# Kernel optimization log

Hardware: AMD Instinct MI355X
Metric: run time of the kernel (lower is better)

## Reference

```python
import math
import jax, jax.numpy as jnp
from jax import lax

D_MODEL = 1024
BATCH = 8
SEQ = 4096
DEPTH = 2

GRID_W = 64
CTX_LEN = 256
N_EVEN = (DEPTH + 1) // 2
N_ODD = DEPTH // 2
EPS = 1e-6

NA_HEADS = 8
NA_HEAD_DIM = 64
D_A = NA_HEADS * NA_HEAD_DIM
NA_WIN_H_MAX = 8
NA_WIN_W = 16
D_B = 512
CONV_WIDTH = 31
D_IN_AB = 3 * D_A + 2 * D_B
ML_HEADS = 8
ML_QK_DIM = 64
ML_V_DIM = 128
D_CQK = ML_HEADS * ML_QK_DIM
D_CV = ML_HEADS * ML_V_DIM
ML_SHORT_CONV = 5
ML_CHUNK = 128
D_IN_C = 2 * D_CQK + 2 * D_CV + 4 * ML_HEADS
ROPE_BASE = 10000.0
D_FF = ((math.ceil(8 * D_MODEL / 3) + 255) // 256) * 256


def rms_norm(x, g):
    xf = x.astype(jnp.float32)
    y = xf * lax.rsqrt(jnp.mean(xf * xf, axis=-1, keepdims=True) + EPS)
    return (y * g.astype(jnp.float32)).astype(x.dtype)


def layer_norm(x, g, b):
    xf = x.astype(jnp.float32)
    mu = jnp.mean(xf, axis=-1, keepdims=True)
    var = jnp.mean(jnp.square(xf - mu), axis=-1, keepdims=True)
    y = (xf - mu) * lax.rsqrt(var + EPS)
    return (y * g.astype(jnp.float32) + b.astype(jnp.float32)).astype(x.dtype)


def modulate(x, g, shift, scale):
    return rms_norm(x, g) * (1 + scale) + shift


def depthwise_conv(x, w, b):
    width = w.shape[0]
    pad = width // 2
    y = lax.conv_general_dilated(x, w[:, None, :].astype(x.dtype), window_strides=(1,),
                                 padding=[(pad, width - 1 - pad)],
                                 dimension_numbers=('NWC', 'WIO', 'NWC'),
                                 feature_group_count=x.shape[-1])
    return y + b


def rope_1d(xa, pos):
    nf = xa.shape[-1] // 2
    inv = ROPE_BASE ** (-jnp.arange(nf, dtype=jnp.float32) / nf)
    ang = pos.astype(jnp.float32)[:, None] * inv[None, :]
    cos = jnp.cos(ang)[None, :, None, :]
    sin = jnp.sin(ang)[None, :, None, :]
    x1 = xa[..., :nf].astype(jnp.float32)
    x2 = xa[..., nf:].astype(jnp.float32)
    return jnp.concatenate([x1 * cos - x2 * sin, x1 * sin + x2 * cos], axis=-1).astype(xa.dtype)


def axial_rope(x, row_pos, col_pos):
    half = x.shape[-1] // 2
    return jnp.concatenate([rope_1d(x[..., :half], row_pos), rope_1d(x[..., half:], col_pos)], axis=-1)


def swiglu(h, w_gate, w_up, w_down):
    return (jax.nn.silu(h @ w_gate) * (h @ w_up)) @ w_down


def neighbourhood_attention(q, k, v, k_ctx, v_ctx, rpb):
    B, T, H, dh = q.shape
    rows = T // GRID_W
    win_h = min(NA_WIN_H_MAX, rows)
    n_loc = win_h * NA_WIN_W
    qg = q.reshape(B, rows, GRID_W, H, dh)
    kg = k.reshape(B, rows, GRID_W, H, dh)
    vg = v.reshape(B, rows, GRID_W, H, dh)
    col = jnp.arange(GRID_W)
    c0 = jnp.clip(col - NA_WIN_W // 2, 0, GRID_W - NA_WIN_W)
    col_idx = c0[:, None] + jnp.arange(NA_WIN_W)[None, :]
    col_rel = col_idx - col[:, None] + (NA_WIN_W - 1)
    rpb_cols = rpb[:, :, col_rel]

    def row_block(r):
        r0 = jnp.clip(r - win_h // 2, 0, rows - win_h)
        q_r = lax.dynamic_index_in_dim(qg, r, axis=1, keepdims=False)
        k_rows = lax.dynamic_slice_in_dim(kg, r0, win_h, axis=1)
        v_rows = lax.dynamic_slice_in_dim(vg, r0, win_h, axis=1)
        k_win = k_rows[:, :, col_idx]
        v_win = v_rows[:, :, col_idx]
        s_loc = jnp.einsum('bchd,bacwhd->bhcaw', q_r, k_win).astype(jnp.float32)
        row_rel = r0 + jnp.arange(win_h) - r + (NA_WIN_H_MAX - 1)
        bias = jnp.take(rpb_cols, row_rel, axis=1).transpose(0, 2, 1, 3)
        s_loc = (s_loc + bias[None].astype(jnp.float32)).reshape(B, H, GRID_W, n_loc)
        s_ctx = jnp.einsum('bchd,bnhd->bhcn', q_r, k_ctx).astype(jnp.float32)
        p = jax.nn.softmax(jnp.concatenate([s_loc, s_ctx], axis=-1), axis=-1).astype(v.dtype)
        p_loc = p[..., :n_loc].reshape(B, H, GRID_W, win_h, NA_WIN_W)
        p_ctx = p[..., n_loc:]
        return (jnp.einsum('bhcaw,bacwhd->bchd', p_loc, v_win)
                + jnp.einsum('bhcn,bnhd->bchd', p_ctx, v_ctx))

    o = lax.map(row_block, jnp.arange(rows))
    return o.transpose(1, 0, 2, 3, 4).reshape(B, T, H * dh)


def na_conv_mixer(h_lat, h_ctx, w_in, q_g, k_g, rpb, conv_w, conv_b, ln_g, ln_b, w_out, ctx_out):
    def project(h):
        B, T, _ = h.shape
        q, k, v, u, gt = jnp.split(h @ w_in, [D_A, 2 * D_A, 3 * D_A, 3 * D_A + D_B], axis=-1)
        heads = lambda a: a.reshape(B, T, NA_HEADS, NA_HEAD_DIM)
        q = rms_norm(heads(q), q_g) * NA_HEAD_DIM ** -0.5
        k = rms_norm(heads(k), k_g)
        return q, k, heads(v), u * jax.nn.sigmoid(gt)

    def conv_module(glu):
        y = depthwise_conv(glu, conv_w, conv_b)
        return jax.nn.silu(layer_norm(y, ln_g, ln_b))

    qc, kc, vc, glu_c = project(h_ctx)
    ql, kl, vl, glu_l = project(h_lat)
    att_lat = neighbourhood_attention(ql, kl, vl, kc, vc, rpb)
    out_lat = jnp.concatenate([att_lat, conv_module(glu_l)], axis=-1) @ w_out
    out_ctx = None
    if ctx_out:
        B, N = qc.shape[:2]
        s = jnp.einsum('bnhd,bmhd->bhnm', qc, kc).astype(jnp.float32)
        p = jax.nn.softmax(s, axis=-1).astype(vc.dtype)
        att_c = jnp.einsum('bhnm,bmhd->bnhd', p, vc).reshape(B, N, D_A)
        out_ctx = jnp.concatenate([att_c, conv_module(glu_c)], axis=-1) @ w_out
    return out_lat, out_ctx


def mlstm_chunkwise(q, k, v, ig, lf, state, return_h):
    B, H, T, dk = q.shape
    L = min(ML_CHUNK, T)
    nc = T // L

    def chunks(a):
        a = a.astype(jnp.float32).reshape(a.shape[:2] + (nc, L) + a.shape[3:])
        return jnp.moveaxis(a, 2, 0)

    causal = jnp.tril(jnp.ones((L, L), dtype=bool))

    def step(carry, xs):
        S, n, m = carry
        qc, kc, vc, igc, lfc = xs
        b = jnp.cumsum(lfc, axis=-1)
        b_end = b[..., -1]
        w_end = b_end[..., None] - b + igc
        m_new = jnp.maximum(b_end + m, jnp.max(w_end, axis=-1))
        decay = jnp.exp(b_end + m - m_new)
        wk = jnp.exp(w_end - m_new[..., None])
        S_new = decay[..., None, None] * S + jnp.einsum('bhl,bhlk,bhlv->bhkv', wk, kc, vc)
        n_new = decay[..., None] * n + jnp.einsum('bhl,bhlk->bhk', wk, kc)
        if not return_h:
            return (S_new, n_new, m_new), None
        g = b + m[..., None]
        dmat = jnp.where(causal, b[..., :, None] - b[..., None, :] + igc[..., None, :], -jnp.inf)
        m_q = jnp.maximum(g, jnp.max(dmat, axis=-1))
        p = jnp.exp(dmat - m_q[..., None]) * jnp.einsum('bhik,bhjk->bhij', qc, kc)
        inter = jnp.exp(g - m_q)
        num = inter[..., None] * jnp.einsum('bhik,bhkv->bhiv', qc, S) + jnp.einsum('bhij,bhjv->bhiv', p, vc)
        den = inter * jnp.einsum('bhik,bhk->bhi', qc, n) + jnp.sum(p, axis=-1)
        h = num / jnp.maximum(jnp.abs(den), jnp.exp(-m_q))[..., None]
        return (S_new, n_new, m_new), h

    carry, h = lax.scan(step, state, (chunks(q), chunks(k), chunks(v), chunks(ig), chunks(lf)))
    if return_h:
        h = jnp.moveaxis(h, 0, 2).reshape(B, H, T, -1)
    return h, carry


def mlstm_mixer(h_lat, h_ctx, w_in, conv_w, conv_b, gate_b, norm_g, w_out, row_pos, col_pos, ctx_out):
    def project(h, use_rope):
        B, T, _ = h.shape
        qk, v, o, gates = jnp.split(h @ w_in, [2 * D_CQK, 2 * D_CQK + D_CV, 2 * D_CQK + 2 * D_CV], axis=-1)
        qk = jax.nn.silu(depthwise_conv(qk, conv_w, conv_b))
        q, k = jnp.split(qk, 2, axis=-1)
        q = q.reshape(B, T, ML_HEADS, ML_QK_DIM) * ML_QK_DIM ** -0.5
        k = k.reshape(B, T, ML_HEADS, ML_QK_DIM)
        if use_rope:
            q = axial_rope(q, row_pos, col_pos)
            k = axial_rope(k, row_pos, col_pos)
        v = v.reshape(B, T, ML_HEADS, ML_V_DIM)
        heads = lambda a: jnp.transpose(a, (0, 2, 1, 3))
        g = jnp.transpose(gates.astype(jnp.float32) + gate_b.astype(jnp.float32), (0, 2, 1))
        ig_f, ig_b, fg_f, fg_b = jnp.split(g, 4, axis=1)
        return (heads(q), heads(k), heads(v), o, ig_f, ig_b,
                jax.nn.log_sigmoid(fg_f), jax.nn.log_sigmoid(fg_b))

    rev = lambda a: jnp.flip(a, axis=2)
    qc, kc, vc, oc, igf_c, igb_c, lff_c, lfb_c = project(h_ctx, False)
    ql, kl, vl, ol, igf_l, igb_l, lff_l, lfb_l = project(h_lat, True)
    B, H = ql.shape[:2]
    zero = (jnp.zeros((B, H, ML_QK_DIM, ML_V_DIM), jnp.float32),
            jnp.zeros((B, H, ML_QK_DIM), jnp.float32),
            jnp.zeros((B, H), jnp.float32))
    hcf, st_f = mlstm_chunkwise(qc, kc, vc, igf_c, lff_c, zero, ctx_out)
    hcb, st_b = mlstm_chunkwise(rev(qc), rev(kc), rev(vc), rev(igb_c), rev(lfb_c), zero, ctx_out)
    hlf, _ = mlstm_chunkwise(ql, kl, vl, igf_l, lff_l, st_f, True)
    hlb, _ = mlstm_chunkwise(rev(ql), rev(kl), rev(vl), rev(igb_l), rev(lfb_l), st_b, True)

    def finish(h, o):
        Bh, Hh, T, dv = h.shape
        h = rms_norm(jnp.transpose(h, (0, 2, 1, 3)), norm_g.reshape(Hh, dv)).reshape(Bh, T, Hh * dv)
        return (h.astype(o.dtype) * jax.nn.sigmoid(o)) @ w_out

    out_lat = finish(hlf + rev(hlb), ol)
    out_ctx = finish(hcf + rev(hcb), oc) if ctx_out else None
    return out_lat, out_ctx


def setup_inputs(seed: int = 0) -> dict:
    key = jax.random.key(seed)
    ks = iter(jax.random.split(key, 40))
    nrm = lambda shape, s: jax.random.normal(next(ks), shape, jnp.float32) * s
    D = D_MODEL
    inp = {}
    inp['x'] = nrm((BATCH, SEQ, D), 1.0)
    inp['c'] = nrm((BATCH, D), 1.0)
    inp['ctx'] = nrm((BATCH, CTX_LEN, D), 1.0)
    inp['c_ctx'] = nrm((D,), 1.0)
    inp['ada_w'] = nrm((DEPTH, D, 6 * D), 0.5 * D ** -0.5)
    inp['ada_b'] = nrm((DEPTH, 6 * D), 0.02)
    inp['norm_mix_g'] = 1.0 + nrm((DEPTH, D), 0.02)
    inp['norm_ffn_g'] = 1.0 + nrm((DEPTH, D), 0.02)
    inp['ffn_w_gate'] = nrm((DEPTH, D, D_FF), D ** -0.5)
    inp['ffn_w_up'] = nrm((DEPTH, D, D_FF), D ** -0.5)
    inp['ffn_w_down'] = nrm((DEPTH, D_FF, D), D_FF ** -0.5)
    inp['ab_w_in'] = nrm((N_EVEN, D, D_IN_AB), D ** -0.5)
    inp['na_q_norm_g'] = 1.0 + nrm((N_EVEN, NA_HEAD_DIM), 0.02)
    inp['na_k_norm_g'] = 1.0 + nrm((N_EVEN, NA_HEAD_DIM), 0.02)
    inp['na_rpb'] = nrm((N_EVEN, NA_HEADS, 2 * NA_WIN_H_MAX - 1, 2 * NA_WIN_W - 1), 0.1)
    inp['conv_w'] = nrm((N_EVEN, CONV_WIDTH, D_B), CONV_WIDTH ** -0.5)
    inp['conv_b'] = nrm((N_EVEN, D_B), 0.02)
    inp['conv_ln_g'] = 1.0 + nrm((N_EVEN, D_B), 0.02)
    inp['conv_ln_b'] = nrm((N_EVEN, D_B), 0.02)
    inp['ab_w_out'] = nrm((N_EVEN, D_A + D_B, D), (D_A + D_B) ** -0.5)
    inp['ml_w_in'] = nrm((N_ODD, D, D_IN_C), D ** -0.5)
    inp['ml_conv_w'] = nrm((N_ODD, ML_SHORT_CONV, 2 * D_CQK), ML_SHORT_CONV ** -0.5)
    inp['ml_conv_b'] = nrm((N_ODD, 2 * D_CQK), 0.02)
    inp['ml_gate_b'] = jnp.concatenate([nrm((N_ODD, 2 * ML_HEADS), 0.1),
                                        3.0 + nrm((N_ODD, 2 * ML_HEADS), 0.5)], axis=-1)
    inp['ml_norm_g'] = 1.0 + nrm((N_ODD, D_CV), 0.02)
    inp['ml_w_out'] = nrm((N_ODD, D_CV, D), D_CV ** -0.5)
    return inp


def reference(x, c, ctx, c_ctx, ada_w, ada_b, norm_mix_g, norm_ffn_g, ffn_w_gate, ffn_w_up, ffn_w_down,
              ab_w_in, na_q_norm_g, na_k_norm_g, na_rpb, conv_w, conv_b, conv_ln_g, conv_ln_b, ab_w_out,
              ml_w_in, ml_conv_w, ml_conv_b, ml_gate_b, ml_norm_g, ml_w_out):
    T = x.shape[1]
    t = jnp.arange(T)
    row_pos = t // GRID_W
    col_pos = t % GRID_W
    s_lat = jax.nn.silu(c)
    s_ctx = jax.nn.silu(c_ctx)
    for l in range(DEPTH):
        last = l == DEPTH - 1
        j = l // 2
        mod_lat = (s_lat @ ada_w[l] + ada_b[l])[:, None, :]
        mod_ctx = s_ctx @ ada_w[l] + ada_b[l]
        sh1, sc1, g1, sh2, sc2, g2 = jnp.split(mod_lat, 6, axis=-1)
        csh1, csc1, cg1, csh2, csc2, cg2 = jnp.split(mod_ctx, 6, axis=-1)
        h_lat = modulate(x, norm_mix_g[l], sh1, sc1)
        h_ctx = modulate(ctx, norm_mix_g[l], csh1, csc1)
        if l % 2 == 0:
            out_lat, out_ctx = na_conv_mixer(h_lat, h_ctx, ab_w_in[j], na_q_norm_g[j], na_k_norm_g[j], na_rpb[j],
                                             conv_w[j], conv_b[j], conv_ln_g[j], conv_ln_b[j], ab_w_out[j],
                                             not last)
        else:
            out_lat, out_ctx = mlstm_mixer(h_lat, h_ctx, ml_w_in[j], ml_conv_w[j], ml_conv_b[j], ml_gate_b[j],
                                           ml_norm_g[j], ml_w_out[j], row_pos, col_pos, not last)
        x = x + g1 * out_lat
        x = x + g2 * swiglu(modulate(x, norm_ffn_g[l], sh2, sc2), ffn_w_gate[l], ffn_w_up[l], ffn_w_down[l])
        if not last:
            ctx = ctx + cg1 * out_ctx
            ctx = ctx + cg2 * swiglu(modulate(ctx, norm_ffn_g[l], csh2, csc2),
                                     ffn_w_gate[l], ffn_w_up[l], ffn_w_down[l])
    return x
```

## Files before the change

kernel.hip:

```cpp
#include <hip/hip_runtime.h>
#include <hip/hip_cooperative_groups.h>
#include <cstdio>
#include <cstdint>
namespace cg = cooperative_groups;
#ifndef REPMASK
#define REPMASK 0
#endif

namespace pg8 {
#define PG8_LAS __attribute__((address_space(3)))
typedef unsigned short bf16_t;
typedef short bf16x8 __attribute__((ext_vector_type(8)));
typedef float f32x4 __attribute__((ext_vector_type(4)));
typedef unsigned u32x4 __attribute__((ext_vector_type(4)));
typedef unsigned u32x2 __attribute__((ext_vector_type(2)));
constexpr int BM = 256, BK = 64, HALF = 128, HTB = HALF * BK * 2  , STAGE_BYTES = 8 * HTB, NXCD = 8, WGM = 4;

__host__ __device__ __forceinline__ int lds_byte(int r, int c) { const int st = (r >> 4) * 2 + (c >> 5), rr = r & 15, cc = c & 31, ob = rr * 64 + cc * 2; return st * 1024 + (ob ^ (((ob >> 9) & 1) << 5)); }
__host__ __device__ __forceinline__ void stage_rc(int b, int& R, int& C) { const int st = b / 1024, sb = b % 1024, swz = sb ^ (((sb >> 9) & 1) << 5); R = (st >> 1) * 16 + swz / 64; C = (st & 1) * 32 + (swz % 64) / 2; }
__host__ __device__ __forceinline__ int perm32(int rho) { const int n = rho >> 4, i = rho & 15; return 8 * (i >> 2) + 4 * n + (i & 3); }

struct Unit { int pm, pn; };
struct Gemm { const bf16_t* A; const bf16_t* Bt; int M, N, K; };

struct StaticOrder {
    int nM, nN, nwg, G, c;
    __host__ __device__ void init(int M, int N, int G_, int c_) { nM = M / BM; nN = N / BM; nwg = nM * nN; G = G_; c = c_; }
    __host__ __device__ bool next(int i, Unit& u) const {
        const long L = (long)i * G + c; if (L >= nwg) return false;
        int wgid = (int)L; { const int q = nwg / NXCD, r = nwg % NXCD, xcd = wgid % NXCD, off = wgid / NXCD; wgid = (xcd < r ? xcd * (q + 1) : r * (q + 1) + (xcd - r) * q) + off; }
        const int nig = WGM * nN, gid = wgid / nig, fm = gid * WGM, gsz = (nM - fm) < WGM ? (nM - fm) : WGM;
        u.pm = fm + ((wgid % nig) % gsz); u.pn = (wgid % nig) / gsz; return true;
    }
    __device__ __forceinline__ void a_ready(const Unit&) const {}
    __device__ __forceinline__ void done(const Unit&) const {}
};


struct OneUnit { int pm, pn, valid;
    __device__ __forceinline__ bool next(int i, Unit& u) const { if (i != 0 || !valid) return false; u.pm = pm; u.pn = pn; return true; }
    __device__ __forceinline__ void a_ready(const Unit&) const {}
    __device__ __forceinline__ void done(const Unit&) const {} };
struct XcdPanels { int x, j, nb, P, PL, pm0, pmx, nN;
    __device__ __forceinline__ bool next(int i, Unit& u) const {
        const int t = i * nb + j; if (j < 0 || t >= P * nN) return false;
        int grp = t / (2 * nN), r = t - grp * 2 * nN; const int gsz = (P - 2 * grp) >= 2 ? 2 : 1;
        const int idx = 2 * grp + (gsz == 2 ? (r & 1) : 0); u.pn = gsz == 2 ? (r >> 1) : r;
        u.pm = idx < PL ? pm0 + x * PL + idx : pmx + x; return true; }
    __device__ __forceinline__ void a_ready(const Unit&) const {}
    __device__ __forceinline__ void done(const Unit&) const {} };

__device__ __forceinline__ unsigned cvt_pk_bf16(float lo, float hi) { unsigned r; asm volatile("v_cvt_pk_bf16_f32 %0, %1, %2" : "=v"(r) : "v"(lo), "v"(hi)); return r; }
__device__ __forceinline__ u32x4 pack8(const f32x4 v0, const f32x4 v1) { u32x4 w; w.x = cvt_pk_bf16(v0[0], v0[1]); w.y = cvt_pk_bf16(v0[2], v0[3]); w.z = cvt_pk_bf16(v1[0], v1[1]); w.w = cvt_pk_bf16(v1[2], v1[3]); return w; }
__device__ __forceinline__ float fast_sigmoid(float x) { return __builtin_amdgcn_rcpf(1.0f + __expf(-x)); }

struct EpiStore {
    static constexpr bool PERM = true, AFTER_DRAIN = false;
    bf16_t* O; int ldc;
    __device__ __forceinline__ void operator()(const f32x4 (&acc)[2][2][4][2], const Unit& u, int wr, int wc, int fr, int fq) const {
        const int row0 = u.pm * BM + wr * 64 + fr, col0 = u.pn * BM + wc * 32 + 8 * fq;
#pragma unroll
        for (int ai = 0; ai < 2; ++ai)
#pragma unroll
            for (int m = 0; m < 4; ++m) { bf16_t* rowp = O + (size_t)(row0 + ai * HALF + m * 16) * ldc + col0;
#pragma unroll
                for (int bj = 0; bj < 2; ++bj) *(u32x4*)(rowp + bj * HALF) = pack8(acc[ai][bj][m][0], acc[ai][bj][m][1]); }
    }
};
struct EpiStoreGLU {
    static constexpr bool PERM = true, AFTER_DRAIN = false;
    bf16_t* O; int ldc;
    __device__ __forceinline__ void operator()(const f32x4 (&acc)[2][2][4][2], const Unit& u, int wr, int wc, int fr, int fq) const {
        const int row0 = u.pm * BM + wr * 64 + fr;
        if (u.pn < 6) {
            const int col0 = u.pn * BM + wc * 32 + 8 * fq;
#pragma unroll
            for (int ai = 0; ai < 2; ++ai)
#pragma unroll
                for (int m = 0; m < 4; ++m) { bf16_t* rowp = O + (size_t)(row0 + ai * HALF + m * 16) * ldc + col0;
#pragma unroll
                    for (int bj = 0; bj < 2; ++bj) *(u32x4*)(rowp + bj * HALF) = pack8(acc[ai][bj][m][0], acc[ai][bj][m][1]); }
        } else {
            const int col0 = 1536 + (u.pn - 6) * HALF + wc * 32 + 8 * fq;
#pragma unroll
            for (int ai = 0; ai < 2; ++ai)
#pragma unroll
                for (int m = 0; m < 4; ++m) { f32x4 o[2];
#pragma unroll
                    for (int n = 0; n < 2; ++n)
#pragma unroll
                        for (int e = 0; e < 4; ++e) o[n][e] = acc[ai][0][m][n][e] * fast_sigmoid(acc[ai][1][m][n][e]);
                    *(u32x4*)(O + (size_t)(row0 + ai * HALF + m * 16) * ldc + col0) = pack8(o[0], o[1]); }
        }
    }
};
struct EpiResid {
    static constexpr bool PERM = true, AFTER_DRAIN = false;
    const bf16_t* res_lat; const bf16_t* res_ctx; const float* rgm; float* out; const float* gate;
    __device__ __forceinline__ void operator()(const f32x4 (&acc)[2][2][4][2], const Unit& u, int wr, int wc, int fr, int fq) const {
        const int base = u.pm * BM; const int bb = base < 32768 ? (base >> 12) : 8; const bf16_t* res = base < 32768 ? res_lat : res_ctx;
        const int row0 = base + wr * 64 + fr, col0 = u.pn * BM + wc * 32 + 8 * fq;
        f32x4 gv[2][2], rgv[2][2];
#pragma unroll
        for (int bj = 0; bj < 2; ++bj)
#pragma unroll
            for (int n = 0; n < 2; ++n) { gv[bj][n] = *(const f32x4*)(gate + (size_t)bb * 6144 + col0 + bj * HALF + 4 * n); rgv[bj][n] = *(const f32x4*)(rgm + (size_t)bb * 1024 + col0 + bj * HALF + 4 * n); }
#pragma unroll
        for (int ai = 0; ai < 2; ++ai)
#pragma unroll
            for (int m = 0; m < 4; ++m) { const size_t ro = (size_t)(row0 + ai * HALF + m * 16) * 1024 + col0;
#pragma unroll
                for (int bj = 0; bj < 2; ++bj)
#pragma unroll
                    for (int n = 0; n < 2; ++n) { const size_t ix = ro + bj * HALF + 4 * n; const u32x2 rw = *(const u32x2*)(res + ix);
                        const f32x4 r = {__builtin_bit_cast(float, rw.x << 16), __builtin_bit_cast(float, rw.x & 0xffff0000u), __builtin_bit_cast(float, rw.y << 16), __builtin_bit_cast(float, rw.y & 0xffff0000u)};
                        *(f32x4*)(out + ix) = r * rgv[bj][n] + gv[bj][n] * acc[ai][bj][m][n]; } }
    }
};
struct EpiSwiGLU {
    static constexpr bool PERM = true, AFTER_DRAIN = false;
    bf16_t* O; int ldc;
    __device__ __forceinline__ void operator()(const f32x4 (&acc)[2][2][4][2], const Unit& u, int wr, int wc, int fr, int fq) const {
        const int row0 = u.pm * BM + wr * 64 + fr, col0 = u.pn * HALF + wc * 32 + 8 * fq;
#pragma unroll
        for (int ai = 0; ai < 2; ++ai)
#pragma unroll
            for (int m = 0; m < 4; ++m) {
                f32x4 o[2];
#pragma unroll
                for (int n = 0; n < 2; ++n)
#pragma unroll
                    for (int e = 0; e < 4; ++e) { const float g = acc[ai][0][m][n][e], up = acc[ai][1][m][n][e]; o[n][e] = g * fast_sigmoid(g) * up; }
                *(u32x4*)(O + (size_t)(row0 + ai * HALF + m * 16) * ldc + col0) = pack8(o[0], o[1]);
            }
    }
};
struct EpiMlIn {
    static constexpr bool PERM = true, AFTER_DRAIN = false;
    bf16_t* O; float* gates; const float* gate_b;
    __device__ __forceinline__ void operator()(const f32x4 (&acc)[2][2][4][2], const Unit& u, int wr, int wc, int fr, int fq) const {
        const int row0 = u.pm * BM + wr * 64 + fr;
        if (u.pn < 12) {
            const int col0 = u.pn * BM + wc * 32 + 8 * fq;
#pragma unroll
            for (int ai = 0; ai < 2; ++ai)
#pragma unroll
                for (int m = 0; m < 4; ++m) { bf16_t* rowp = O + (size_t)(row0 + ai * HALF + m * 16) * 3072 + col0;
#pragma unroll
                    for (int bj = 0; bj < 2; ++bj) *(u32x4*)(rowp + bj * HALF) = pack8(acc[ai][bj][m][0], acc[ai][bj][m][1]); }
        } else if (wc == 0) {
            const int col0 = 8 * fq;
#pragma unroll
            for (int ai = 0; ai < 2; ++ai)
#pragma unroll
                for (int m = 0; m < 4; ++m)
#pragma unroll
                    for (int n = 0; n < 2; ++n) { f32x4 v = acc[ai][0][m][n] + *(const f32x4*)(gate_b + col0 + 4 * n);
                        if (col0 >= 16) {
#pragma unroll
                            for (int e = 0; e < 4; ++e) { const float x = v[e]; v[e] = fminf(x, 0.f) - log1pf(__expf(-fabsf(x))); } }
                        *(f32x4*)(gates + (size_t)(row0 + ai * HALF + m * 16) * 32 + col0 + 4 * n) = v; }
        }
    }
};


template <bool RES_SCALED> struct EpiResid2 {
    static constexpr bool PERM = true, AFTER_DRAIN = false;
    const void* res_lat; const void* res_ctx; const float* rgm; const float* gate; const float* gm; bf16_t* A2; float* rss;
    __device__ __forceinline__ void operator()(const f32x4 (&acc)[2][2][4][2], const Unit& u, int wr, int wc, int fr, int fq) const {
        const int base = u.pm * BM; const int bb = base < 32768 ? (base >> 12) : 8; const void* res = base < 32768 ? res_lat : res_ctx;
        const int row0 = base + wr * 64 + fr, col0 = u.pn * BM + wc * 32 + 8 * fq;
        f32x4 gv[2][2], gmv[2][2], rgv[2][2];
#pragma unroll
        for (int bj = 0; bj < 2; ++bj)
#pragma unroll
            for (int n = 0; n < 2; ++n) { gv[bj][n] = *(const f32x4*)(gate + (size_t)bb * 6144 + col0 + bj * HALF + 4 * n); gmv[bj][n] = *(const f32x4*)(gm + (size_t)bb * 1024 + col0 + bj * HALF + 4 * n);
                if constexpr (RES_SCALED) rgv[bj][n] = *(const f32x4*)(rgm + (size_t)bb * 1024 + col0 + bj * HALF + 4 * n); else rgv[bj][n] = (f32x4){1.f, 1.f, 1.f, 1.f}; }
#pragma unroll
        for (int ai = 0; ai < 2; ++ai)
#pragma unroll
            for (int m = 0; m < 4; ++m) { const int row = row0 + ai * HALF + m * 16; const size_t ro = (size_t)row * 1024 + col0; float ss = 0.f;
#pragma unroll
                for (int bj = 0; bj < 2; ++bj) { f32x4 r[2];
                    if constexpr (RES_SCALED) { const u32x4 rw = *(const u32x4*)((const bf16_t*)res + ro + bj * HALF);
                        r[0] = (f32x4){__builtin_bit_cast(float, rw.x << 16), __builtin_bit_cast(float, rw.x & 0xffff0000u), __builtin_bit_cast(float, rw.y << 16), __builtin_bit_cast(float, rw.y & 0xffff0000u)} * rgv[bj][0];
                        r[1] = (f32x4){__builtin_bit_cast(float, rw.z << 16), __builtin_bit_cast(float, rw.z & 0xffff0000u), __builtin_bit_cast(float, rw.w << 16), __builtin_bit_cast(float, rw.w & 0xffff0000u)} * rgv[bj][1]; }
                    else { r[0] = *(const f32x4*)((const float*)res + ro + bj * HALF); r[1] = *(const f32x4*)((const float*)res + ro + bj * HALF + 4); }
                    f32x4 o[2];
#pragma unroll
                    for (int n = 0; n < 2; ++n) { o[n] = r[n] + gv[bj][n] * acc[ai][bj][m][n]; ss += (o[n][0] * o[n][0] + o[n][1] * o[n][1]) + (o[n][2] * o[n][2] + o[n][3] * o[n][3]); }
                    *(u32x4*)(A2 + ro + bj * HALF) = pack8(o[0] * gmv[bj][0], o[1] * gmv[bj][1]); }
                ss += __shfl_xor(ss, 16); ss += __shfl_xor(ss, 32);
                if (fq == 0) (void)__hip_atomic_fetch_add(rss + row, ss, __ATOMIC_RELAXED, __HIP_MEMORY_SCOPE_AGENT); }
    }
};
struct EpiSwiGLU2 {
    static constexpr bool PERM = true, AFTER_DRAIN = false;
    bf16_t* O; int ldc; const float* rss; const float* shw; int ldn;
    __device__ __forceinline__ void operator()(const f32x4 (&acc)[2][2][4][2], const Unit& u, int wr, int wc, int fr, int fq) const {
        const int base = u.pm * BM; const int bb = base < 32768 ? (base >> 12) : 8;
        const int row0 = base + wr * 64 + fr, col0 = u.pn * HALF + wc * 32 + 8 * fq, bcol0 = u.pn * BM + wc * 32 + 8 * fq;
        f32x4 sg[2], su[2];
#pragma unroll
        for (int n = 0; n < 2; ++n) { sg[n] = *(const f32x4*)(shw + (size_t)bb * ldn + bcol0 + 4 * n); su[n] = *(const f32x4*)(shw + (size_t)bb * ldn + bcol0 + HALF + 4 * n); }
#pragma unroll
        for (int ai = 0; ai < 2; ++ai)
#pragma unroll
            for (int m = 0; m < 4; ++m) { const int row = row0 + ai * HALF + m * 16; const float rstd = rsqrtf(rss[row] * (1.f / 1024.f) + 1e-6f);
                f32x4 o[2];
#pragma unroll
                for (int n = 0; n < 2; ++n)
#pragma unroll
                    for (int e = 0; e < 4; ++e) { const float g = acc[ai][0][m][n][e] * rstd + sg[n][e], up = acc[ai][1][m][n][e] * rstd + su[n][e]; o[n][e] = g * fast_sigmoid(g) * up; }
                *(u32x4*)(O + (size_t)row * ldc + col0) = pack8(o[0], o[1]);
            }
    }
};
struct EpiMlIn2 {
    static constexpr bool PERM = true, AFTER_DRAIN = false;
    bf16_t* O; float* gates; const float* gate_b; const float* rss; const float* shw;
    __device__ __forceinline__ void operator()(const f32x4 (&acc)[2][2][4][2], const Unit& u, int wr, int wc, int fr, int fq) const {
        const int base = u.pm * BM; const int bb = base < 32768 ? (base >> 12) : 8;
        const int row0 = base + wr * 64 + fr;
        if (u.pn < 12) {
            const int col0 = u.pn * BM + wc * 32 + 8 * fq;
            f32x4 sv[2][2];
#pragma unroll
            for (int bj = 0; bj < 2; ++bj)
#pragma unroll
                for (int n = 0; n < 2; ++n) sv[bj][n] = *(const f32x4*)(shw + (size_t)bb * 3328 + col0 + bj * HALF + 4 * n);
#pragma unroll
            for (int ai = 0; ai < 2; ++ai)
#pragma unroll
                for (int m = 0; m < 4; ++m) { const int row = row0 + ai * HALF + m * 16; const float rstd = rsqrtf(rss[row] * (1.f / 1024.f) + 1e-6f); bf16_t* rowp = O + (size_t)row * 3072 + col0;
#pragma unroll
                    for (int bj = 0; bj < 2; ++bj) *(u32x4*)(rowp + bj * HALF) = pack8(acc[ai][bj][m][0] * rstd + sv[bj][0], acc[ai][bj][m][1] * rstd + sv[bj][1]); }
        } else if (wc == 0) {
            const int col0 = 8 * fq;
#pragma unroll
            for (int ai = 0; ai < 2; ++ai)
#pragma unroll
                for (int m = 0; m < 4; ++m) { const int row = row0 + ai * HALF + m * 16; const float rstd = rsqrtf(rss[row] * (1.f / 1024.f) + 1e-6f);
#pragma unroll
                    for (int n = 0; n < 2; ++n) { f32x4 v = acc[ai][0][m][n] * rstd + *(const f32x4*)(shw + (size_t)bb * 3328 + 3072 + col0 + 4 * n) + *(const f32x4*)(gate_b + col0 + 4 * n);
                        if (col0 >= 16) {
#pragma unroll
                            for (int e = 0; e < 4; ++e) { const float x = v[e]; v[e] = fminf(x, 0.f) - log1pf(__expf(-fabsf(x))); } }
                        *(f32x4*)(gates + (size_t)row * 32 + col0 + 4 * n) = v; } }
        }
    }
};

template <class Epi, class Sched, bool ALIGN_EPI = false, bool SP2 = false>
__device__ __forceinline__ void gemm_phase(PG8_LAS unsigned char* lds, const Gemm g, const Sched& S, const Epi& E) {
    const int tid = threadIdx.x, wid = __builtin_amdgcn_readfirstlane(tid >> 6), lane = tid & 63, wr = wid >> 2, wc = wid & 3, fr = lane & 15, fq = lane >> 4;
    const int K = g.K, nt = K / BK;
    unsigned voffA[2], voffB[2];
#pragma unroll
    for (int i = 0; i < 2; ++i) { int R, C; stage_rc(tid * 16 + i * 8192, R, C); const int Rb = Epi::PERM ? ((R & ~31) + perm32(R & 31)) : R;
        voffA[i] = (unsigned)(R * K + C) * 2u; voffB[i] = (unsigned)(Rb * K + C) * 2u; }
    const size_t kstep = (size_t)(BK * 2);
    const size_t hstep = (size_t)HALF * K * 2;
    const size_t tstep = 2 * hstep;
    const unsigned ldsw = (unsigned)wid * 1024u;
    const int aoff = lds_byte(wr * 64 + fr, fq * 8), boff = lds_byte(wc * 32 + fr, fq * 8);
#define PG8_SA(b, h) (((b) * 2 + (h)) * HTB)
#define PG8_SB(b, h) ((4 + (b) * 2 + (h)) * HTB)
#define PG8_STAGE(bufoff, gbase, voff) do { _Pragma("unroll") for (int _i = 0; _i < 2; ++_i) \
        __builtin_amdgcn_global_load_lds((const unsigned*)((const char*)(gbase) + (voff)[_i]), (PG8_LAS unsigned*)(lds + (bufoff) + ldsw + _i * 8192), 16, 0, 0); } while (0)
#define PG8_LDA(dst, b, h) do { _Pragma("unroll") for (int m = 0; m < 4; ++m) _Pragma("unroll") for (int k = 0; k < 2; ++k) dst[m][k] = *(const PG8_LAS bf16x8*)(lds + PG8_SA(b, h) + aoff + m * 2048 + k * 1024); } while (0)
#define PG8_LDB(dst, b, h) do { _Pragma("unroll") for (int n = 0; n < 2; ++n) _Pragma("unroll") for (int k = 0; k < 2; ++k) dst[n][k] = *(const PG8_LAS bf16x8*)(lds + PG8_SB(b, h) + boff + n * 2048 + k * 1024); } while (0)
#define PG8_MMA(ai, bj, At, Bt) do { __builtin_amdgcn_s_setprio(1); _Pragma("unroll") for (int m = 0; m < 4; ++m) _Pragma("unroll") for (int n = 0; n < 2; ++n) _Pragma("unroll") for (int k = 0; k < 2; ++k) \
        acc[ai][bj][m][n] = __builtin_amdgcn_mfma_f32_16x16x32_bf16(Bt[n][k], At[m][k], acc[ai][bj][m][n], 0, 0, 0); __builtin_amdgcn_s_setprio(0); } while (0)
#define PG8_WAIT_V(n) asm volatile("s_waitcnt vmcnt(" #n ")" ::: "memory")
#define PG8_WAIT_L(n) asm volatile("s_waitcnt lgkmcnt(" #n ")" ::: "memory")
#define PG8_BAR __builtin_amdgcn_s_barrier()
#define PG8_SCHED __builtin_amdgcn_sched_barrier(0)
    Unit cur, nxt; int ui = 0;
    if (!S.next(0, cur)) return;
    f32x4 acc[2][2][4][2];
#pragma unroll
    for (int a = 0; a < 2; ++a)
#pragma unroll
        for (int b = 0; b < 2; ++b)
#pragma unroll
            for (int m = 0; m < 4; ++m)
#pragma unroll
                for (int n = 0; n < 2; ++n) acc[a][b][m][n] = (f32x4){0.f, 0.f, 0.f, 0.f};
    bf16x8 At[4][2], B0[2][2], B1[2][2];
    const char* cA = (const char*)g.A + (size_t)cur.pm * tstep; const char* cB = (const char*)g.Bt + (size_t)cur.pn * tstep;
    S.a_ready(cur);
    if constexpr (SP2) {
        PG8_STAGE(PG8_SB(0, 0), cB, voffB); PG8_STAGE(PG8_SB(0, 1), cB + hstep, voffB); PG8_STAGE(PG8_SA(0, 0), cA, voffA); PG8_STAGE(PG8_SA(0, 1), cA + hstep, voffA);
        if (wr == 1) PG8_BAR;
        PG8_WAIT_V(2); PG8_BAR;
        PG8_STAGE(PG8_SB(1, 0), cB + kstep, voffB); PG8_STAGE(PG8_SA(1, 0), cA + kstep, voffA); PG8_STAGE(PG8_SB(1, 1), cB + hstep + kstep, voffB);
        PG8_WAIT_V(6); PG8_BAR;
    } else {
        PG8_STAGE(PG8_SB(0, 0), cB, voffB); PG8_STAGE(PG8_SA(0, 0), cA, voffA); PG8_STAGE(PG8_SB(0, 1), cB + hstep, voffB); PG8_STAGE(PG8_SA(0, 1), cA + hstep, voffA);
        if (wr == 1) PG8_BAR;
        PG8_WAIT_V(4); PG8_BAR;
        PG8_STAGE(PG8_SB(1, 0), cB + kstep, voffB); PG8_STAGE(PG8_SA(1, 0), cA + kstep, voffA); PG8_STAGE(PG8_SB(1, 1), cB + hstep + kstep, voffB);
        PG8_WAIT_V(6); PG8_BAR;
    }
    for (;;) {
        const bool has_next = S.next(ui + 1, nxt);
        const char* nA = has_next ? (const char*)g.A + (size_t)nxt.pm * tstep : cA; const char* nB = has_next ? (const char*)g.Bt + (size_t)nxt.pn * tstep : cB;
        for (int t = 0; t < nt; t += 2) {
            const bool last = (t == nt - 2);
            const char* a1 = cA + (size_t)(t + 1) * kstep;
            const char* a2 = last ? nA : cA + (size_t)(t + 2) * kstep; const char* b2 = last ? nB : cB + (size_t)(t + 2) * kstep;
            const char* a3 = a2 + kstep; const char* b3 = b2 + kstep;
            if (last && has_next) S.a_ready(nxt);
            if constexpr (SP2) {
            PG8_LDB(B0, 0, 0); PG8_LDB(B1, 0, 1); PG8_SCHED; PG8_LDA(At, 0, 0); PG8_STAGE(PG8_SA(1, 1), a1 + hstep, voffA);
            PG8_WAIT_V(8); PG8_WAIT_L(0); PG8_BAR; PG8_MMA(0, 0, At, B0); PG8_MMA(0, 1, At, B1); PG8_BAR; PG8_SCHED;
            PG8_LDA(At, 0, 1); PG8_STAGE(PG8_SB(0, 0), b2, voffB); PG8_STAGE(PG8_SB(0, 1), b2 + hstep, voffB); PG8_STAGE(PG8_SA(0, 0), a2, voffA);
            PG8_WAIT_V(8); PG8_WAIT_L(0); PG8_BAR; PG8_MMA(1, 0, At, B0); PG8_MMA(1, 1, At, B1); PG8_BAR; PG8_SCHED;
            PG8_LDB(B0, 1, 0); PG8_LDB(B1, 1, 1); PG8_SCHED; PG8_LDA(At, 1, 0); PG8_STAGE(PG8_SA(0, 1), a2 + hstep, voffA);
            PG8_WAIT_V(8); PG8_WAIT_L(0); PG8_BAR; PG8_MMA(0, 0, At, B0); PG8_MMA(0, 1, At, B1); PG8_BAR; PG8_SCHED;
            PG8_LDA(At, 1, 1); PG8_STAGE(PG8_SB(1, 0), b3, voffB); PG8_STAGE(PG8_SB(1, 1), b3 + hstep, voffB); PG8_STAGE(PG8_SA(1, 0), a3, voffA);
            PG8_WAIT_V(8); PG8_WAIT_L(0); PG8_BAR; PG8_MMA(1, 0, At, B0); PG8_MMA(1, 1, At, B1); PG8_BAR; PG8_SCHED;
            } else {
            PG8_LDB(B0, 0, 0); PG8_SCHED; PG8_LDA(At, 0, 0); PG8_STAGE(PG8_SA(1, 1), a1 + hstep, voffA);
            PG8_WAIT_L(8); PG8_BAR; PG8_WAIT_L(0); PG8_MMA(0, 0, At, B0); PG8_BAR; PG8_SCHED;
            PG8_LDB(B1, 0, 1); PG8_STAGE(PG8_SB(0, 0), b2, voffB);
            PG8_BAR; PG8_WAIT_L(0); PG8_MMA(0, 1, At, B1); PG8_BAR;
            PG8_LDA(At, 0, 1); PG8_STAGE(PG8_SA(0, 0), a2, voffA);
            PG8_BAR; PG8_WAIT_L(0); PG8_MMA(1, 0, At, B0); PG8_BAR; PG8_SCHED;
            PG8_STAGE(PG8_SB(0, 1), b2 + hstep, voffB);
            PG8_WAIT_V(6); PG8_BAR; PG8_MMA(1, 1, At, B1); PG8_BAR;
            PG8_LDB(B0, 1, 0); PG8_SCHED; PG8_LDA(At, 1, 0); PG8_STAGE(PG8_SA(0, 1), a2 + hstep, voffA);
            PG8_WAIT_L(8); PG8_BAR; PG8_WAIT_L(0); PG8_MMA(0, 0, At, B0); PG8_BAR; PG8_SCHED;
            PG8_LDB(B1, 1, 1); PG8_STAGE(PG8_SB(1, 0), b3, voffB);
            PG8_BAR; PG8_WAIT_L(0); PG8_MMA(0, 1, At, B1); PG8_BAR;
            PG8_LDA(At, 1, 1); PG8_STAGE(PG8_SA(1, 0), a3, voffA);
            PG8_BAR; PG8_WAIT_L(0); PG8_MMA(1, 0, At, B0); PG8_BAR; PG8_SCHED;
            PG8_STAGE(PG8_SB(1, 1), b3 + hstep, voffB);
            PG8_WAIT_V(6); PG8_BAR; PG8_MMA(1, 1, At, B1); PG8_BAR;
            }
        }
        if constexpr (ALIGN_EPI) { if (wr == 0) PG8_BAR; }
        if constexpr (!Epi::AFTER_DRAIN) { E(acc, cur, wr, wc, fr, fq); S.done(cur); }
        if (!has_next) break;
#pragma unroll
        for (int a = 0; a < 2; ++a)
#pragma unroll
            for (int b = 0; b < 2; ++b)
#pragma unroll
                for (int m = 0; m < 4; ++m)
#pragma unroll
                    for (int n = 0; n < 2; ++n) acc[a][b][m][n] = (f32x4){0.f, 0.f, 0.f, 0.f};
        cur = nxt; cA = nA; cB = nB; ++ui;
        if constexpr (ALIGN_EPI) { if (wr == 1) PG8_BAR; }
    }
    PG8_WAIT_V(0);
    if constexpr (!ALIGN_EPI) { if (wr == 0) PG8_BAR; }
    PG8_BAR;
    if constexpr (Epi::AFTER_DRAIN) { E.fused(acc, cur, wr, wc, fr, fq, lds, wid, lane); S.done(cur); }
#undef PG8_SA
#undef PG8_SB
#undef PG8_STAGE
#undef PG8_LDA
#undef PG8_LDB
#undef PG8_MMA
#undef PG8_WAIT_V
#undef PG8_WAIT_L
#undef PG8_BAR
#undef PG8_SCHED
}
}

constexpr int D = 1024, NB = 8, TL = 4096, NCTX = 256, MLAT = NB * TL, MCTX = NB * NCTX, MT = MLAT + MCTX;
constexpr int DFF = 2816, NAB = 2560, NML = 3104, NMLP = 3328, LDQ0 = 2048, LDQ1 = 3072;
constexpr int NTHR = 512, NWAVES = 8;
constexpr float EPS = 1e-6f;
constexpr size_t MiB = 1u << 20;
constexpr size_t WS_MOD = 0;
constexpr size_t WS_W_ABIN = 1 * MiB, WS_W_ABOUT = 6 * MiB, WS_W_GU0 = 8 * MiB, WS_W_GU1 = 19 * MiB, WS_W_DN0 = 30 * MiB, WS_W_DN1 = 36 * MiB, WS_W_MLIN = 42 * MiB, WS_W_MLOUT = 49 * MiB;
constexpr size_t WS_BUFA = 52 * MiB;
constexpr size_t WS_XS = 120 * MiB;
constexpr size_t WS_QKV = 256 * MiB;
constexpr size_t WS_GATES = 460 * MiB;
constexpr size_t WS_CTXQK = 466 * MiB;
constexpr size_t WS_NPREV = 471 * MiB;
constexpr size_t WS_MPREV = 473 * MiB;
constexpr size_t WS_RSS = 474 * MiB;
constexpr size_t WS_SHW = 475 * MiB;
constexpr size_t WS_GM = 476 * MiB;
constexpr size_t WS_END = 477 * MiB;
constexpr size_t WS_BAR = 512 * 1024;
constexpr size_t WS_BAR_BYTES = 16384;
constexpr int LDS_BYTES = 147456;
constexpr int LDS_XB_OFF = 131072 + 256;

#define LAS __attribute__((address_space(3)))
typedef unsigned short bf16;
typedef short bf16x8 __attribute__((ext_vector_type(8)));
typedef short s16x4 __attribute__((ext_vector_type(4)));
typedef float f32x4 __attribute__((ext_vector_type(4)));
typedef unsigned u32x4 __attribute__((ext_vector_type(4)));
typedef unsigned u32x2 __attribute__((ext_vector_type(2)));

__device__ __forceinline__ float bf2f(unsigned h) { return __builtin_bit_cast(float, h << 16); }
__device__ __forceinline__ float bflo(unsigned w) { return __builtin_bit_cast(float, w << 16); }
__device__ __forceinline__ float bfhi(unsigned w) { return __builtin_bit_cast(float, w & 0xffff0000u); }
__device__ __forceinline__ unsigned f2bf(float f) { unsigned u = __builtin_bit_cast(unsigned, f); return (u + 0x7fffu + ((u >> 16) & 1u)) >> 16; }
typedef float f32x2_t __attribute__((ext_vector_type(2))); typedef __bf16 bf16x2_t __attribute__((ext_vector_type(2)));
__device__ __forceinline__ unsigned pk2(float lo, float hi) { const f32x2_t v = {lo, hi}; const bf16x2_t b = __builtin_convertvector(v, bf16x2_t); return __builtin_bit_cast(unsigned, b); }
__device__ __forceinline__ float wave_sum(float v) {
#pragma unroll
    for (int o = 1; o < 64; o <<= 1) v += __shfl_xor(v, o);
    return v;
}
__device__ __forceinline__ float wave_max(float v) {
#pragma unroll
    for (int o = 1; o < 64; o <<= 1) v = fmaxf(v, __shfl_xor(v, o));
    return v;
}
__device__ __forceinline__ float fast_sig(float x) { return __builtin_amdgcn_rcpf(1.0f + __expf(-x)); }
__device__ __forceinline__ float silu_f(float x) { return x * __builtin_amdgcn_rcpf(1.0f + __expf(-x)); }
__device__ __forceinline__ void unpack8(const u32x4 w, float (&f)[8]) { f[0] = bflo(w.x); f[1] = bfhi(w.x); f[2] = bflo(w.y); f[3] = bfhi(w.y); f[4] = bflo(w.z); f[5] = bfhi(w.z); f[6] = bflo(w.w); f[7] = bfhi(w.w); }
__device__ __forceinline__ u32x4 pack8f(const float (&f)[8]) { u32x4 w; w.x = pk2(f[0], f[1]); w.y = pk2(f[2], f[3]); w.z = pk2(f[4], f[5]); w.w = pk2(f[6], f[7]); return w; }
typedef short v4i16_t __attribute__((ext_vector_type(4)));
__device__ __forceinline__ s16x4 trread(const LAS char* p) { return __builtin_bit_cast(s16x4, __builtin_amdgcn_ds_read_tr16_b64_v4i16((LAS v4i16_t*)p)); }
__device__ __forceinline__ bf16x8 cat44(const s16x4 a, const s16x4 b) { bf16x8 r; r[0] = a[0]; r[1] = a[1]; r[2] = a[2]; r[3] = a[3]; r[4] = b[0]; r[5] = b[1]; r[6] = b[2]; r[7] = b[3]; return r; }
#define MFMA16(a, b, c) __builtin_amdgcn_mfma_f32_16x16x32_bf16((a), (b), (c), 0, 0, 0)

struct Params {
    const float* in[26]; float* out; unsigned char* ws; int ph_lo, ph_hi; int rep, pad;
};

__device__ __forceinline__ void transpose_matrix(const float* W, int K, int N, bf16* WT, int kind, LAS float* scr, int gw, int NGW, int lane, int& start) {
    const int nblk = N / 32, items = nblk * (K / 64);
    int first = gw - start; if (first < 0) first += NGW;
    for (int it = first; it < items; it += NGW) {
        const int kb = it / nblk, nb = it % nblk, k0 = 64 * kb, n0 = 32 * nb;
        { const int kr = lane >> 3, nc = lane & 7; f32x4 v[8];
#pragma unroll
          for (int i = 0; i < 8; ++i) v[i] = *(const f32x4*)(W + (size_t)(k0 + 8 * i + kr) * N + n0 + 4 * nc);
#pragma unroll
          for (int i = 0; i < 8; ++i) { LAS float* sp = scr + (8 * i + kr) * 33 + 4 * nc; sp[0] = v[i][0]; sp[1] = v[i][1]; sp[2] = v[i][2]; sp[3] = v[i][3]; } }
        asm volatile("s_waitcnt lgkmcnt(0)" ::: "memory");
        const int drow0 = kind == 0 ? n0 : (kind == 3 ? (n0 < 1536 ? n0 : (n0 < 2048 ? 1536 + ((n0 - 1536) >> 7) * 256 + ((n0 - 1536) & 127) : 1536 + ((n0 - 2048) >> 7) * 256 + 128 + ((n0 - 2048) & 127)))
                                                  : ((n0 >> 7) * 256 + (kind == 2 ? 128 : 0) + (n0 & 127)));
        const int c = lane & 7;
#pragma unroll
        for (int j = 0; j < 4; ++j) { const int n = (lane >> 3) + 8 * j; const LAS float* s = scr + (8 * c) * 33 + n;
            u32x4 o; o.x = pk2(s[0 * 33], s[1 * 33]); o.y = pk2(s[2 * 33], s[3 * 33]); o.z = pk2(s[4 * 33], s[5 * 33]); o.w = pk2(s[6 * 33], s[7 * 33]);
            *(u32x4*)(WT + (size_t)(drow0 + n) * K + k0 + 8 * c) = o; }
        asm volatile("s_waitcnt lgkmcnt(0)" ::: "memory");
    }
    start = (start + items) % NGW;
}

__device__ __forceinline__ void phase_prologue(const Params& p, LAS unsigned char* lds, int tid, int lane, int wave) {
    unsigned char* ws = p.ws;
    const int gw = blockIdx.x * NWAVES + wave, NGW = gridDim.x * NWAVES;
    LAS float* scr = (LAS float*)(lds + wave * 8704);
    int start = 0;
    transpose_matrix(p.in[11], D, NAB, (bf16*)(ws + WS_W_ABIN), 3, scr, gw, NGW, lane, start);
    __syncthreads();
    LAS float* sv = (LAS float*)lds;
    LAS float* part = (LAS float*)(lds + 40960);
    for (int i = tid; i < 9 * 1024; i += NTHR) { const float c = i < 8192 ? p.in[1][i] : p.in[3][i - 8192]; sv[i] = silu_f(c); }
    __syncthreads();
    float* mod = (float*)(ws + WS_MOD);
    for (int item = blockIdx.x; item < 192; item += gridDim.x) {
        const int l = item / 96, cgp = item % 96, col = cgp * 64 + lane;
        const float* W = p.in[4] + (size_t)l * D * 6144 + col;
        float a[9];
#pragma unroll
        for (int b = 0; b < 9; ++b) a[b] = 0.f;
#pragma unroll 16
        for (int k = wave * 128; k < wave * 128 + 128; ++k) { const float wv = W[(size_t)k * 6144];
#pragma unroll
            for (int b = 0; b < 9; ++b) a[b] += sv[b * 1024 + k] * wv; }
#pragma unroll
        for (int b = 0; b < 9; ++b) part[(wave * 9 + b) * 64 + lane] = a[b];
        __syncthreads();
        for (int i = tid; i < 576; i += NTHR) { const int b = i >> 6, ln = i & 63; float s = 0.f;
#pragma unroll
            for (int w = 0; w < 8; ++w) s += part[(w * 9 + b) * 64 + ln];
            mod[(size_t)(l * 9 + b) * 6144 + cgp * 64 + ln] = s + p.in[5][l * 6144 + cgp * 64 + ln]; }
        __syncthreads();
    }
}


__device__ __forceinline__ void phase_aux(const Params& p, LAS unsigned char* lds, int tid, int lane, int wave) {
    unsigned char* ws = p.ws; const float* mod = (const float*)(ws + WS_MOD);
    const int gt = blockIdx.x * NTHR + tid, NGT = gridDim.x * NTHR;
    const int gw = blockIdx.x * NWAVES + wave, NGW = gridDim.x * NWAVES;
    float* rss = (float*)(ws + WS_RSS); for (int i = gt; i < 3 * MT; i += NGT) rss[i] = 0.f;
    float* gm = (float*)(ws + WS_GM);
    for (int i = gt; i < 3 * 9 * 1024; i += NGT) { const int s = i / 9216, r = i % 9216, bb = r >> 10, k = r & 1023;
        const float* ng = s == 1 ? p.in[6] + D : (s == 0 ? p.in[7] : p.in[7] + D); const int l = s == 0 ? 0 : 1; const int sc_off = s == 1 ? 1024 : 4096;
        const float gmv_ = ng[k] * (1.0f + mod[(size_t)(l * 9 + bb) * 6144 + sc_off + k]); gm[i] = gmv_; gm[3 * 9216 + i] = fabsf(gmv_) > 1e-30f ? 1.0f / gmv_ : 0.f; }
    __syncthreads();
}
__device__ __forceinline__ void shw_compute(const Params& p, int s, int rank, int nblk, LAS unsigned char* lds, int tid, int lane, int wave) {
    unsigned char* ws = p.ws; const float* mod = (const float*)(ws + WS_MOD);
    const int gw = rank * NWAVES + wave, NGW = nblk * NWAVES;
    LAS float* shl = (LAS float*)lds;
    float* shw = (float*)(ws + WS_SHW);
    const int l = s == 0 ? 0 : 1, sh_off = s == 1 ? 0 : 3072, N = s == 1 ? NMLP : 2 * DFF;
    const bf16* Wt = (const bf16*)(ws + (s == 0 ? WS_W_GU0 : (s == 1 ? WS_W_MLIN : WS_W_GU1)));
    float* dst = shw + (s == 0 ? 0 : (s == 1 ? 9 * 5632 : 9 * 5632 + 9 * 3328));
    __syncthreads();
    for (int i = tid; i < 9 * 1024; i += NTHR) shl[i] = mod[(size_t)(l * 9 + (i >> 10)) * 6144 + sh_off + (i & 1023)];
    __syncthreads();
    for (int n = gw; n < N; n += NGW) {
        float w[16]; { const u32x4* wp = (const u32x4*)(Wt + (size_t)n * D + lane * 16); float t8[8]; unpack8(wp[0], t8);
#pragma unroll
            for (int e = 0; e < 8; ++e) w[e] = t8[e];
            unpack8(wp[1], t8);
#pragma unroll
            for (int e = 0; e < 8; ++e) w[8 + e] = t8[e]; }
        float res = 0.f;
#pragma unroll
        for (int bb = 0; bb < 9; ++bb) { float a = 0.f; const LAS f32x4* sp = (const LAS f32x4*)(shl + bb * 1024 + lane * 16);
#pragma unroll
            for (int j = 0; j < 4; ++j) { const f32x4 sv = sp[j]; a += (w[4 * j] * sv[0] + w[4 * j + 1] * sv[1]) + (w[4 * j + 2] * sv[2] + w[4 * j + 3] * sv[3]); }
            a = wave_sum(a); if (lane == bb) res = a; }
        if (lane < 9) dst[(size_t)lane * N + n] = res;
    }
    __syncthreads();
}
__device__ __forceinline__ void side_weights(const Params& p, int set, int rank, int nblk, LAS unsigned char* lds, int tid, int lane, int wave) {
    unsigned char* ws = p.ws;
    const int gw = rank * NWAVES + wave, NGW = nblk * NWAVES;
    LAS float* scr = (LAS float*)(lds + wave * 8704);
    int start = 0;
    if (set == 0) {
        transpose_matrix(p.in[19], D, D, (bf16*)(ws + WS_W_ABOUT), 0, scr, gw, NGW, lane, start);
        transpose_matrix(p.in[8], D, DFF, (bf16*)(ws + WS_W_GU0), 1, scr, gw, NGW, lane, start);
        transpose_matrix(p.in[9], D, DFF, (bf16*)(ws + WS_W_GU0), 2, scr, gw, NGW, lane, start);
    } else if (set == 1) {
        transpose_matrix(p.in[10], DFF, D, (bf16*)(ws + WS_W_DN0), 0, scr, gw, NGW, lane, start);
        transpose_matrix(p.in[20], D, NML, (bf16*)(ws + WS_W_MLIN), 0, scr, gw, NGW, lane, start);
        u32x4* z = (u32x4*)(ws + WS_W_MLIN + (size_t)NML * D * 2); const int n16 = (NMLP - NML) * D * 2 / 16;
        for (int i = rank * NTHR + tid; i < n16; i += nblk * NTHR) z[i] = (u32x4){0u, 0u, 0u, 0u};
    } else {
        transpose_matrix(p.in[25], D, D, (bf16*)(ws + WS_W_MLOUT), 0, scr, gw, NGW, lane, start);
        transpose_matrix(p.in[8] + (size_t)D * DFF, D, DFF, (bf16*)(ws + WS_W_GU1), 1, scr, gw, NGW, lane, start);
        transpose_matrix(p.in[9] + (size_t)D * DFF, D, DFF, (bf16*)(ws + WS_W_GU1), 2, scr, gw, NGW, lane, start);
        transpose_matrix(p.in[10] + (size_t)DFF * D, DFF, D, (bf16*)(ws + WS_W_DN1), 0, scr, gw, NGW, lane, start);
    }
    __syncthreads();
}

__device__ __forceinline__ void phase_norm(const float* __restrict__ src_lat, const float* __restrict__ src_ctx, const float* __restrict__ g, const float* __restrict__ modl, int sh_off, int sc_off, int Mrows, bf16* __restrict__ H, int lane, int wave) {
    const int gw = blockIdx.x * NWAVES + wave, NGW = gridDim.x * NWAVES;
    f32x4 gv[4];
#pragma unroll
    for (int j = 0; j < 4; ++j) gv[j] = ((const f32x4*)g)[lane + 64 * j];
#pragma unroll 2
    for (int row = gw; row < Mrows; row += NGW) {
        const float* src = row < MLAT ? src_lat : src_ctx; const int bb = row < MLAT ? (row >> 12) : 8;
        const f32x4* xr = (const f32x4*)(src + (size_t)row * D) + lane;
        f32x4 v[4]; float ss = 0.f;
#pragma unroll
        for (int j = 0; j < 4; ++j) { v[j] = xr[64 * j]; ss += (v[j].x * v[j].x + v[j].y * v[j].y) + (v[j].z * v[j].z + v[j].w * v[j].w); }
        const float rstd = rsqrtf(wave_sum(ss) * (1.f / D) + EPS);
        const f32x4* sc = (const f32x4*)(modl + (size_t)bb * 6144 + sc_off) + lane; const f32x4* sh = (const f32x4*)(modl + (size_t)bb * 6144 + sh_off) + lane;
        u32x2* o = (u32x2*)(H + (size_t)row * D) + lane;
#pragma unroll
        for (int j = 0; j < 4; ++j) { const f32x4 y = v[j] * rstd * gv[j] * (sc[64 * j] + 1.0f) + sh[64 * j]; u32x2 w; w.x = pk2(y.x, y.y); w.y = pk2(y.z, y.w); o[64 * j] = w; }
    }
}

__device__ __forceinline__ void phase_qknorm(bf16* QKV, const float* qg, const float* kg, int lane, int wave) {
    const int gw = blockIdx.x * NWAVES + wave, NGW = gridDim.x * NWAVES;
    float gq[8], gk[8];
#pragma unroll
    for (int e = 0; e < 8; ++e) { gq[e] = qg[(lane & 7) * 8 + e] * 0.125f; gk[e] = kg[(lane & 7) * 8 + e]; }
    for (int item = gw; item < MT * 2; item += NGW) {
        const int row = item >> 1, half = item & 1;
        u32x4* ptr = (u32x4*)(QKV + (size_t)row * LDQ0 + half * 512) + lane;
        float f[8]; unpack8(*ptr, f);
        float ss = 0.f;
#pragma unroll
        for (int e = 0; e < 8; ++e) ss += f[e] * f[e];
        ss += __shfl_xor(ss, 1); ss += __shfl_xor(ss, 2); ss += __shfl_xor(ss, 4);
        const float rstd = rsqrtf(ss * (1.f / 64.f) + EPS);
#pragma unroll
        for (int e = 0; e < 8; ++e) f[e] = f[e] * rstd * (half ? gk[e] : gq[e]);
        *ptr = pack8f(f);
    }
}

__device__ __forceinline__ void phase_conv(const bf16* QKV, const float* cw, const float* cb, const float* lng, const float* lnb, bf16* ATT, LAS unsigned char* lds, int tid, int lane, int wave) {
    LAS unsigned short* glu = (LAS unsigned short*)lds;
    LAS float* ybuf = (LAS float*)(lds + 65536);
    float w[31];
#pragma unroll
    for (int i = 0; i < 31; ++i) w[i] = cw[i * 512 + tid];
    const float bias = cb[tid];
    float lg[8], lb[8];
#pragma unroll
    for (int e = 0; e < 8; ++e) { lg[e] = lng[lane * 8 + e]; lb[e] = lnb[lane * 8 + e]; }
    u32x4 ru[8];
#define CONV_LOAD(it_) do { int sb_, sl_, t0_; if ((it_) < 1024) { sb_ = ((it_) >> 7) * TL; sl_ = TL; t0_ = ((it_) & 127) * 32; } else { const int j_ = (it_) - 1024; sb_ = MLAT + (j_ >> 3) * NCTX; sl_ = NCTX; t0_ = (j_ & 7) * 32; } \
        _Pragma("unroll") for (int ps_ = 0; ps_ < 8; ++ps_) { const int i_ = ps_ * 8 + (tid >> 6); const int t_ = t0_ - 15 + i_; ru[ps_] = (u32x4){0u, 0u, 0u, 0u}; \
            if (i_ < 62 && t_ >= 0 && t_ < sl_) ru[ps_] = *(const u32x4*)(QKV + (size_t)(sb_ + t_) * LDQ0 + 1536 + lane * 8); } } while (0)
    if ((int)blockIdx.x < 1088) CONV_LOAD((int)blockIdx.x);
    for (int it = blockIdx.x; it < 1088; it += gridDim.x) {
        int seq_base, t0;
        if (it < 1024) { seq_base = (it >> 7) * TL; t0 = (it & 127) * 32; } else { const int j = it - 1024; seq_base = MLAT + (j >> 3) * NCTX; t0 = (j & 7) * 32; }
#pragma unroll
        for (int ps = 0; ps < 8; ++ps) { const int i = ps * 8 + (tid >> 6); if (i < 62) *(LAS u32x4*)(glu + i * 512 + lane * 8) = ru[ps]; }
        if (it + (int)gridDim.x < 1088) CONV_LOAD(it + (int)gridDim.x);
        __syncthreads();
        for (int tg = 0; tg < 4; ++tg) {
            float v[38];
#pragma unroll
            for (int j = 0; j < 38; ++j) v[j] = bf2f(glu[(tg * 8 + j) * 512 + tid]);
#pragma unroll
            for (int t = 0; t < 8; ++t) { float a = bias;
#pragma unroll
                for (int k = 0; k < 31; ++k) a += v[t + k] * w[k];
                ybuf[(tg * 8 + t) * 512 + tid] = a; }
        }
        __syncthreads();
#pragma unroll
        for (int q = 0; q < 4; ++q) { const int t = wave * 4 + q; const LAS f32x4* yp = (const LAS f32x4*)(ybuf + t * 512 + lane * 8);
            const f32x4 a = yp[0], b = yp[1]; float f[8] = {a.x, a.y, a.z, a.w, b.x, b.y, b.z, b.w};
            float s = 0.f;
#pragma unroll
            for (int e = 0; e < 8; ++e) s += f[e];
            const float mu = wave_sum(s) * (1.f / 512.f); float s2 = 0.f;
#pragma unroll
            for (int e = 0; e < 8; ++e) { f[e] -= mu; s2 += f[e] * f[e]; }
            const float rstd = rsqrtf(wave_sum(s2) * (1.f / 512.f) + EPS);
#pragma unroll
            for (int e = 0; e < 8; ++e) f[e] = silu_f(f[e] * rstd * lg[e] + lb[e]);
            *(u32x4*)(ATT + (size_t)(seq_base + t0 + t) * D + 512 + lane * 8) = pack8f(f); }
    }
    __syncthreads();
}

constexpr int AVS = 144;
template <int NQR>
__device__ __forceinline__ void attn_wave(const bf16* QKV, int tq0, int h, int krlo, int nkr, int tkloc0, int tkctx0, const LAS float* rpbh, int rbase, int qc0, int kc0, bf16* ATT, LAS char* vl, int lane, const LAS float* gqk) {
    const int fr = lane & 15, g = lane >> 4, q4 = (lane & 15) >> 2, p4 = lane & 3;
    bf16x8 qf[NQR][2]; f32x4 oacc[NQR][4]; float lrun[NQR]; int r0q[NQR];
    const float sref = __builtin_bit_cast(float, __builtin_amdgcn_readfirstlane(__builtin_bit_cast(int, gqk[64])));
#pragma unroll
    for (int qr = 0; qr < NQR; ++qr) {
        const bf16* qp = QKV + (size_t)(tq0 + 64 * qr + fr) * LDQ0 + h * 64 + 8 * g;
        { float a8[8], b8[8]; unpack8(*(const u32x4*)qp, a8); unpack8(*(const u32x4*)(qp + 32), b8); float ss = 0.f;
#pragma unroll
          for (int e = 0; e < 8; ++e) ss += a8[e] * a8[e] + b8[e] * b8[e];
          ss += __shfl_xor(ss, 16); ss += __shfl_xor(ss, 32); const float rq = rsqrtf(ss * (1.f / 64.f) + EPS);
#pragma unroll
          for (int e = 0; e < 8; ++e) { a8[e] *= rq * gqk[8 * g + e]; b8[e] *= rq * gqk[32 + 8 * g + e]; }
          qf[qr][0] = __builtin_bit_cast(bf16x8, pack8f(a8)); qf[qr][1] = __builtin_bit_cast(bf16x8, pack8f(b8)); }
#pragma unroll
        for (int c = 0; c < 4; ++c) oacc[qr][c] = (f32x4){0.f, 0.f, 0.f, 0.f};
        lrun[qr] = 0.f; r0q[qr] = min(max(rbase + qr - 4, 0), 56);
    }
    const int ns = nkr + 8;
    const int qcol = qc0 + fr; const int lo = min(max(qcol - 8, 0), 48);
    bf16x8 kf[4]; u32x4 vv[4];
    {
        const int tk0 = nkr > 0 ? tkloc0 : tkctx0;
        const bf16* kp = QKV + (size_t)(tk0 + fr) * LDQ0 + 512 + h * 64 + 8 * g;
        kf[0] = *(const bf16x8*)kp; kf[1] = *(const bf16x8*)(kp + 32); kf[2] = *(const bf16x8*)(kp + 16 * LDQ0); kf[3] = *(const bf16x8*)(kp + 16 * LDQ0 + 32);
#pragma unroll
        for (int i = 0; i < 4; ++i) { const int c = lane + 64 * i; vv[i] = *(const u32x4*)(QKV + (size_t)(tk0 + (c >> 3)) * LDQ0 + 1024 + h * 64 + (c & 7) * 8); }
    }
    for (int s = 0; s < ns; ++s) {
        bf16x8 kn[4]; u32x4 vn[4];
        if (s + 1 < ns) {
            const int tk0 = (s + 1) < nkr ? tkloc0 + (s + 1) * 64 : tkctx0 + (s + 1 - nkr) * 32;
            const bf16* kp = QKV + (size_t)(tk0 + fr) * LDQ0 + 512 + h * 64 + 8 * g;
            kn[0] = *(const bf16x8*)kp; kn[1] = *(const bf16x8*)(kp + 32); kn[2] = *(const bf16x8*)(kp + 16 * LDQ0); kn[3] = *(const bf16x8*)(kp + 16 * LDQ0 + 32);
#pragma unroll
            for (int i = 0; i < 4; ++i) { const int c = lane + 64 * i; vn[i] = *(const u32x4*)(QKV + (size_t)(tk0 + (c >> 3)) * LDQ0 + 1024 + h * 64 + (c & 7) * 8); }
        } else {
#pragma unroll
            for (int i = 0; i < 4; ++i) { kn[i] = kf[i]; vn[i] = vv[i]; }
        }
#pragma unroll
        for (int i = 0; i < 4; ++i) { const int c = lane + 64 * i; *(LAS u32x4*)(vl + (c >> 3) * AVS + (c & 7) * 16) = vv[i]; }
        asm volatile("s_waitcnt lgkmcnt(0)" ::: "memory");
        bf16x8 vfr[4];
#pragma unroll
        for (int c = 0; c < 4; ++c) vfr[c] = cat44(trread(vl + (4 * g + q4) * AVS + (16 * c + 4 * p4) * 2), trread(vl + (16 + 4 * g + q4) * AVS + (16 * c + 4 * p4) * 2));
        asm volatile("s_waitcnt lgkmcnt(0)" ::: "memory");
        const bool local = s < nkr; const int kr = krlo + s;
#pragma unroll
        for (int jb = 0; jb < 2; ++jb) { float a8[8], b8[8]; unpack8(__builtin_bit_cast(u32x4, kf[2 * jb]), a8); unpack8(__builtin_bit_cast(u32x4, kf[2 * jb + 1]), b8); float ss = 0.f;
#pragma unroll
            for (int e = 0; e < 8; ++e) ss += a8[e] * a8[e] + b8[e] * b8[e];
            ss += __shfl_xor(ss, 16); ss += __shfl_xor(ss, 32); const float rk = rsqrtf(ss * (1.f / 64.f) + EPS);
#pragma unroll
            for (int e = 0; e < 8; ++e) { a8[e] *= rk; b8[e] *= rk; }
            kf[2 * jb] = __builtin_bit_cast(bf16x8, pack8f(a8)); kf[2 * jb + 1] = __builtin_bit_cast(bf16x8, pack8f(b8)); }
#pragma unroll
        for (int qr = 0; qr < NQR; ++qr) {
            if (!local || (kr >= r0q[qr] && kr < r0q[qr] + 8)) {
                f32x4 st[2];
#pragma unroll
                for (int jb = 0; jb < 2; ++jb) { st[jb] = MFMA16(kf[2 * jb], qf[qr][0], ((f32x4){0.f, 0.f, 0.f, 0.f})); st[jb] = MFMA16(kf[2 * jb + 1], qf[qr][1], st[jb]); }
                float ps = 0.f; float pv[8];
                if (local) {
                    const LAS float* rrow = rpbh + (kr - (rbase + qr) + 7) * 31;
#pragma unroll
                    for (int jb = 0; jb < 2; ++jb)
#pragma unroll
                        for (int e = 0; e < 4; ++e) { const int kcol = kc0 + 16 * jb + 4 * g + e; const bool valid = (kcol >= lo) && (kcol < lo + 16);
                            const int rel = min(max(kcol - qcol + 15, 0), 30); const float bv = valid ? rrow[rel] : -1e30f;
                            const float pe = __builtin_amdgcn_exp2f(st[jb][e] + bv); pv[jb * 4 + e] = pe; ps += pe; }
                } else {
#pragma unroll
                    for (int jb = 0; jb < 2; ++jb)
#pragma unroll
                        for (int e = 0; e < 4; ++e) { const float pe = __builtin_amdgcn_exp2f(st[jb][e] - sref); pv[jb * 4 + e] = pe; ps += pe; }
                }
                lrun[qr] += ps;
                const bf16x8 pf = __builtin_bit_cast(bf16x8, pack8f(pv));
#pragma unroll
                for (int c = 0; c < 4; ++c) oacc[qr][c] = MFMA16(vfr[c], pf, oacc[qr][c]);
            }
        }
#pragma unroll
        for (int i = 0; i < 4; ++i) { kf[i] = kn[i]; vv[i] = vn[i]; }
    }
#pragma unroll
    for (int qr = 0; qr < NQR; ++qr) {
        float lt = lrun[qr]; lt += __shfl_xor(lt, 16); lt += __shfl_xor(lt, 32);
        const float inv = 1.0f / lt;
        bf16* op = ATT + (size_t)(tq0 + 64 * qr + fr) * D + h * 64 + 4 * g;
#pragma unroll
        for (int c = 0; c < 4; ++c) { u32x2 w; w.x = pk2(oacc[qr][c][0] * inv, oacc[qr][c][1] * inv); w.y = pk2(oacc[qr][c][2] * inv, oacc[qr][c][3] * inv); *(u32x2*)(op + 16 * c) = w; }
    }
}

__device__ __forceinline__ void phase_attn(const bf16* QKV, const float* rpb, const float* qg, const float* kg, bf16* ATT, LAS unsigned char* lds, int lane, int wave) {
    const int gw = blockIdx.x * NWAVES + wave, NGW = gridDim.x * NWAVES;
    LAS char* vl = (LAS char*)lds + wave * 4608;
    LAS float* rpbl = (LAS float*)(lds + 40960);
    LAS float* gqk = (LAS float*)(lds + 57344);
    if (threadIdx.x < 64) { const float gv = qg[threadIdx.x] * kg[threadIdx.x] * (0.125f * 1.44269504f); gqk[threadIdx.x] = gv;
        const float bnd = 64.0f * wave_max(fabsf(gv)); if (threadIdx.x == 0) gqk[64] = bnd; }
    __syncthreads();
    { const float bnd = gqk[64]; for (int i = threadIdx.x; i < 8 * 15 * 31; i += NTHR) rpbl[i] = rpb[i] * 1.44269504f - bnd; }
    __syncthreads();
    for (int item = gw; item < 4096; item += NGW) {
        const int cgp = item & 3, h = (item >> 2) & 7, rg = (item >> 5) & 15, b = item >> 9;
        const int rbase = 4 * rg; const int krlo = min(max(rbase - 4, 0), 56); const int krhi = min(max(rbase + 3 - 4, 0), 56) + 8;
        const int kc0 = cgp == 0 ? 0 : (cgp == 1 ? 8 : (cgp == 2 ? 24 : 32));
        attn_wave<4>(QKV, b * TL + rbase * 64 + 16 * cgp, h, krlo, krhi - krlo, b * TL + krlo * 64 + kc0, MLAT + b * NCTX, rpbl + h * 15 * 31, rbase, 16 * cgp, kc0, ATT, vl, lane, gqk);
    }
    for (int item = (gw + NGW / 2) % NGW; item < 1024; item += NGW) {
        const int qg = item & 15, h = (item >> 4) & 7, b = item >> 7;
        attn_wave<1>(QKV, MLAT + b * NCTX + 16 * qg, h, 0, 0, 0, MLAT + b * NCTX, rpbl, 0, 0, 0, ATT, vl, lane, gqk);
    }
}

__device__ __forceinline__ void phase_mlprep(const bf16* __restrict__ QKVO, const float* __restrict__ cw, const float* __restrict__ cb, bf16* __restrict__ QKP, bf16* __restrict__ CTXQK, int lane, int wave) {
    const int gw = blockIdx.x * NWAVES + wave, NGW = gridDim.x * NWAVES;
    for (int half = 0; half < 2; ++half) {
        const int cbase = half * 512 + lane * 8;
        float w[5][8], bias[8];
#pragma unroll
        for (int k = 0; k < 5; ++k)
#pragma unroll
            for (int e = 0; e < 8; ++e) w[k][e] = cw[k * 1024 + cbase + e];
#pragma unroll
        for (int e = 0; e < 8; ++e) bias[e] = cb[cbase + e];
        float inv[8];
#pragma unroll
        for (int e = 0; e < 8; ++e) inv[e] = exp2f(-(float)((lane & 1) * 8 + e) * (13.287712379549449f / 16.f));
        const int mrows = half == 0 ? MLAT : MT;
#pragma unroll 2
        for (int row = gw; row < mrows; row += NGW) {
            int t, len; if (row < MLAT) { t = row & (TL - 1); len = TL; } else { t = (row - MLAT) & (NCTX - 1); len = NCTX; }
            float a[8];
#pragma unroll
            for (int e = 0; e < 8; ++e) a[e] = bias[e];
#pragma unroll
            for (int k = 0; k < 5; ++k) { const int tt = t + k - 2;
                if (tt >= 0 && tt < len) { float f[8]; unpack8(*(const u32x4*)(QKVO + (size_t)(row + k - 2) * LDQ1 + cbase), f);
#pragma unroll
                    for (int e = 0; e < 8; ++e) a[e] += f[e] * w[k][e]; } }
            const float qs = half == 0 ? 0.125f : 1.0f;
#pragma unroll
            for (int e = 0; e < 8; ++e) a[e] = silu_f(a[e]) * qs;
            if (row < MLAT) {
                const float pos = (float)((lane & 4) ? (t & 63) : (t >> 6));
#pragma unroll
                for (int e = 0; e < 8; ++e) { const float ang = pos * inv[e]; const float cs = __cosf(ang), sn = __sinf(ang); const float other = __shfl_xor(a[e], 2);
                    a[e] = (lane & 2) ? (other * sn + a[e] * cs) : (a[e] * cs - other * sn); }
                *(u32x4*)(QKP + (size_t)row * D + cbase) = pack8f(a);
            } else {
                *(u32x4*)(CTXQK + (size_t)(row - MLAT) * D + cbase) = pack8f(a);
            }
        }
    }
}

constexpr int SKS = 144;
__device__ __forceinline__ void phase_mlscan(const bf16* QKVO, const bf16* QKP, const bf16* CTXQK, const float* GATES, bf16* SPREV, float* NPREV, float* MPREV, LAS unsigned char* lds, int tid, int lane, int wave) {
    LAS char* tb = (LAS char*)lds;
    LAS float* lnb = (LAS float*)(lds + 73728);
    LAS float* weT = (LAS float*)(lds + 77824);
    LAS float* totT = (LAS float*)(lds + 95232);
    LAS float* mlocT = totT + 64;
    LAS float* mbefT = totT + 128;
    LAS float* mnewT = totT + 192;
    LAS float* decT = totT + 256;
    const int g = lane >> 4, fr = lane & 15, q4 = (lane & 15) >> 2, p4 = lane & 3;
    const int dvb = wave >> 1, dkb0 = 2 * (wave & 1);
    for (int item = blockIdx.x; item < 256; item += gridDim.x) {
        const int vh = item & 1, dir = (item >> 1) & 1, h = (item >> 2) & 7, b = item >> 5;
#define SCAN_ROW0(st) ((st) < 2 ? MLAT + b * NCTX + (dir ? 1 - (st) : (st)) * 128 : b * TL + (dir ? 31 - ((st) - 2) : (st) - 2) * 128)
#pragma unroll 1
        for (int st = wave; st < 34; st += 8) {
            const int r0 = SCAN_ROW0(st);
            const float* gp = GATES + (size_t)(r0 + 2 * lane) * 32 + dir * 8 + h;
            const float ig0 = gp[0], ig1 = gp[32], lf0 = gp[16], lf1 = gp[48];
            float ps = lf0 + lf1;
#pragma unroll
            for (int o = 1; o < 64; o <<= 1) { const float t = __shfl_up(ps, o); if (lane >= o) ps += t; }
            const float total = __shfl(ps, 63); const float cum1 = ps, cum0 = ps - lf1;
            float we0, we1;
            if (dir == 0) { we0 = total - cum0 + ig0; we1 = total - cum1 + ig1; } else { we0 = (cum0 - lf0) + ig0; we1 = (cum1 - lf1) + ig1; }
            const float mloc = wave_max(fmaxf(we0, we1));
            weT[st * 128 + 2 * lane] = we0; weT[st * 128 + 2 * lane + 1] = we1;
            if (lane == 0) { totT[st] = total; mlocT[st] = mloc; }
        }
        __syncthreads();
        if (wave == 0) {
            float m = 0.f;
#pragma unroll 1
            for (int st = 0; st < 34; ++st) { const float total = totT[st], mloc = mlocT[st]; const float mnew = fmaxf(total + m, mloc); const float dec = __expf(total + m - mnew);
                if (lane == 0) { mbefT[st] = m; mnewT[st] = mnew; decT[st] = dec; } m = mnew; }
        }
        __syncthreads();
        u32x4 nk[2], nv[2];
#define SCAN_LOAD(st) do { const bool ic_ = (st) < 2; const int r0_ = SCAN_ROW0(st); \
            _Pragma("unroll") for (int i_ = 0; i_ < 2; ++i_) { const int id_ = tid + 512 * i_; const int l_ = id_ >> 3, c_ = id_ & 7; \
                const bf16* kp_ = ic_ ? CTXQK + (size_t)(r0_ - MLAT + l_) * D + 512 + h * 64 + c_ * 8 : QKP + (size_t)(r0_ + l_) * D + 512 + h * 64 + c_ * 8; \
                nk[i_] = *(const u32x4*)kp_; nv[i_] = *(const u32x4*)(QKVO + (size_t)(r0_ + l_) * LDQ1 + 1024 + h * 128 + vh * 64 + c_ * 8); } } while (0)
#define SCAN_STAGE(st) do { LAS char* lk_ = tb + ((st) & 1) * 36864; LAS char* lv_ = lk_ + 18432; const float mn_ = mnewT[st]; \
            _Pragma("unroll") for (int i_ = 0; i_ < 2; ++i_) { const int id_ = tid + 512 * i_; const int l_ = id_ >> 3, c_ = id_ & 7; \
                float f_[8]; unpack8(nk[i_], f_); const float wl_ = __expf(weT[(st) * 128 + l_] - mn_); \
                _Pragma("unroll") for (int e_ = 0; e_ < 8; ++e_) f_[e_] *= wl_; \
                *(LAS u32x4*)(lk_ + l_ * SKS + c_ * 16) = pack8f(f_); *(LAS u32x4*)(lv_ + l_ * SKS + c_ * 16) = nv[i_]; } } while (0)
        SCAN_LOAD(0); SCAN_STAGE(0); SCAN_LOAD(1);
        __syncthreads();
        f32x4 acc[2]; acc[0] = (f32x4){0.f, 0.f, 0.f, 0.f}; acc[1] = acc[0];
        float nst = 0.f;
#pragma unroll 1
        for (int step = 0; step < 34; ++step) {
            if (step >= 2) {
                const int cc = dir ? 31 - (step - 2) : step - 2;
                const size_t idx = (size_t)((b * 8 + h) * 2 + dir) * 32 + cc;
#pragma unroll
                for (int t = 0; t < 2; ++t) { u32x2 w; w.x = pk2(acc[t][0], acc[t][1]); w.y = pk2(acc[t][2], acc[t][3]);
                    *(u32x2*)(SPREV + (idx * 64 + 16 * (dkb0 + t) + fr) * 128 + vh * 64 + 16 * dvb + 4 * g) = w; }
                if (vh == 0 && tid < 64) NPREV[idx * 64 + tid] = nst;
                if (vh == 0 && tid == 0) MPREV[idx] = mbefT[step];
            }
            if (step + 1 < 34) { SCAN_STAGE(step + 1); if (step + 2 < 34) SCAN_LOAD(step + 2); }
            const LAS char* lk = tb + (step & 1) * 36864; const LAS char* lv = lk + 18432;
            const float decay = decT[step];
            acc[0] = acc[0] * decay; acc[1] = acc[1] * decay;
#pragma unroll
            for (int s4 = 0; s4 < 4; ++s4) {
                const int rb = (32 * s4 + 8 * g + q4) * SKS;
                const bf16x8 af = cat44(trread(lv + rb + (16 * dvb + 4 * p4) * 2), trread(lv + rb + 4 * SKS + (16 * dvb + 4 * p4) * 2));
#pragma unroll
                for (int t = 0; t < 2; ++t) { const bf16x8 bfr = cat44(trread(lk + rb + (16 * (dkb0 + t) + 4 * p4) * 2), trread(lk + rb + 4 * SKS + (16 * (dkb0 + t) + 4 * p4) * 2));
                    acc[t] = MFMA16(af, bfr, acc[t]); }
            }
            { const int dk = tid & 63, part = tid >> 6; float s = 0.f;
#pragma unroll
              for (int l = 0; l < 16; ++l) s += bf2f(*(const LAS unsigned short*)(lk + (part * 16 + l) * SKS + dk * 2));
              lnb[(step & 1) * 512 + part * 64 + dk] = s; }
            __syncthreads();
            if (tid < 64) { float s = 0.f;
#pragma unroll
                for (int pt = 0; pt < 8; ++pt) s += lnb[(step & 1) * 512 + pt * 64 + tid];
                nst = decay * nst + s; }
        }
        __syncthreads();
#undef SCAN_ROW0
#undef SCAN_LOAD
#undef SCAN_STAGE
    }
}

constexpr int OVS = 272;
__device__ __forceinline__ void phase_mlout(const bf16* QKVO, const bf16* QKP, const float* GATES, const bf16* SPREV, const float* NPREV, const float* MPREV, const float* normg, bf16* HN,
                                            LAS unsigned char* lds, int tid, int lane, int wave) {
    LAS char* lk = (LAS char*)lds; LAS char* lv = (LAS char*)lds + 18432; LAS char* ls = (LAS char*)lds + 53248;
    LAS float* arr = (LAS float*)(lds + 88064);
    const int g = lane >> 4, fr = lane & 15, q4 = (lane & 15) >> 2, p4 = lane & 3;
    u32x4 pvv[4], pss[4]; float pg0 = 0.f, pg1 = 0.f, pl0 = 0.f, pl1 = 0.f, pmp = 0.f, pnp = 0.f; bf16x8 pq[2];
#define MLOUT_LOAD(it_) do { const int c_ = (it_) & 31, h_ = ((it_) >> 5) & 7, b_ = (it_) >> 8; const int r0_ = b_ * TL + c_ * 128; \
        _Pragma("unroll") for (int i_ = 0; i_ < 4; ++i_) { const int id_ = tid + 512 * i_; pvv[i_] = *(const u32x4*)(QKVO + (size_t)(r0_ + (id_ >> 4)) * LDQ1 + 1024 + h_ * 128 + (id_ & 15) * 8); } \
        _Pragma("unroll") for (int i_ = 0; i_ < 4; ++i_) { const int id_ = tid + 512 * i_; const int dr_ = id_ >> 10, rem_ = id_ & 1023; \
            const size_t ix_ = (size_t)((b_ * 8 + h_) * 2 + dr_) * 32 + c_; pss[i_] = *(const u32x4*)(SPREV + (ix_ * 64 + (rem_ >> 4)) * 128 + (rem_ & 15) * 8); } \
        { const int tq_ = r0_ + 16 * wave + fr; const bf16* qp_ = QKP + (size_t)tq_ * D + h_ * 64 + 8 * g; pq[0] = *(const bf16x8*)qp_; pq[1] = *(const bf16x8*)(qp_ + 32); } \
        if (wave < 2) { const size_t ix_ = (size_t)((b_ * 8 + h_) * 2 + wave) * 32 + c_; const float* gp_ = GATES + (size_t)(r0_ + 2 * lane) * 32 + wave * 8 + h_; \
            pg0 = gp_[0]; pg1 = gp_[32]; pl0 = gp_[16]; pl1 = gp_[48]; pmp = MPREV[ix_]; pnp = NPREV[ix_ * 64 + lane]; } } while (0)
    if ((int)blockIdx.x < 2048) MLOUT_LOAD((int)blockIdx.x);
    for (int item = blockIdx.x; item < 2048; item += gridDim.x) {
        const int c = item & 31, h = (item >> 5) & 7, b = item >> 8;
        const int row0 = b * TL + c * 128;
#pragma unroll
        for (int i = 0; i < 2; ++i) { const int id = tid + 512 * i; const int l = id >> 3, c16 = id & 7; *(LAS u32x4*)(lk + l * SKS + c16 * 16) = *(const u32x4*)(QKP + (size_t)(row0 + l) * D + 512 + h * 64 + c16 * 8); }
#pragma unroll
        for (int i = 0; i < 4; ++i) { const int id = tid + 512 * i; const int l = id >> 4, c16 = id & 15; *(LAS u32x4*)(lv + l * OVS + c16 * 16) = pvv[i]; }
#pragma unroll
        for (int i = 0; i < 4; ++i) { const int id = tid + 512 * i; const int dr = id >> 10, rem = id & 1023; const int l = rem >> 4, c16 = rem & 15; *(LAS u32x4*)(ls + dr * 17408 + l * OVS + c16 * 16) = pss[i]; }
        const float cg0 = pg0, cg1 = pg1, cl0 = pl0, cl1 = pl1, cmp_ = pmp, cnp = pnp; bf16x8 qf[2]; qf[0] = pq[0]; qf[1] = pq[1];
        if (item + (int)gridDim.x < 2048) MLOUT_LOAD(item + (int)gridDim.x);
        if (wave < 2) {
            const int dr = wave; const size_t idx = (size_t)((b * 8 + h) * 2 + dr) * 32 + c;
            const float ig0 = cg0, ig1 = cg1, lf0 = cl0, lf1 = cl1;
            float ps = lf0 + lf1;
#pragma unroll
            for (int o = 1; o < 64; o <<= 1) { const float t = __shfl_up(ps, o); if (lane >= o) ps += t; }
            const float total = __shfl(ps, 63);
            float cum0, cum1;
            if (dr == 0) { cum1 = ps; cum0 = ps - lf1; } else { cum0 = total - (ps - lf1 - lf0); cum1 = total - (ps - lf1); }
            const float a0 = ig0 - cum0, a1 = ig1 - cum1;
            float am0, am1;
            if (dr == 0) { float pm = fmaxf(a0, a1);
#pragma unroll
                for (int o = 1; o < 64; o <<= 1) { const float t = __shfl_up(pm, o); if (lane >= o) pm = fmaxf(pm, t); }
                float prev = __shfl_up(pm, 1); if (lane == 0) prev = -1e30f; am0 = fmaxf(prev, a0); am1 = pm;
            } else { float pm = fmaxf(a0, a1);
#pragma unroll
                for (int o = 1; o < 64; o <<= 1) { const float t = __shfl_down(pm, o); if (lane + o < 64) pm = fmaxf(pm, t); }
                float nxt = __shfl_down(pm, 1); if (lane == 63) nxt = -1e30f; am0 = pm; am1 = fmaxf(nxt, a1);
            }
            const float mp = cmp_;
            const float mx0 = fmaxf(mp, am0), mx1 = fmaxf(mp, am1);
            LAS float* ar = arr + dr * 576;
            ar[2 * lane] = a0; ar[2 * lane + 1] = a1;
            ar[128 + 2 * lane] = -mx0; ar[128 + 2 * lane + 1] = -mx1;
            ar[256 + 2 * lane] = __expf(mp - mx0); ar[256 + 2 * lane + 1] = __expf(mp - mx1);
            ar[384 + 2 * lane] = __expf(-(cum0 + mx0)); ar[384 + 2 * lane + 1] = __expf(-(cum1 + mx1));
            ar[512 + lane] = cnp;
        }
        __syncthreads();
        const int tq = row0 + 16 * wave + fr; const int iq = 16 * wave + fr;
        u32x2 cow[8];
#pragma unroll
        for (int d = 0; d < 8; ++d) cow[d] = *(const u32x2*)(QKVO + (size_t)tq * LDQ1 + 2048 + h * 128 + 16 * d + 4 * g);
        float qv[16];
        { float t8[8]; unpack8(__builtin_bit_cast(u32x4, qf[0]), t8);
#pragma unroll
          for (int e = 0; e < 8; ++e) qv[e] = t8[e];
          unpack8(__builtin_bit_cast(u32x4, qf[1]), t8);
#pragma unroll
          for (int e = 0; e < 8; ++e) qv[8 + e] = t8[e]; }
        f32x4 hsum[8];
#pragma unroll
        for (int d = 0; d < 8; ++d) hsum[d] = (f32x4){0.f, 0.f, 0.f, 0.f};
#pragma unroll
        for (int dr = 0; dr < 2; ++dr) {
            const LAS float* ar = arr + dr * 576;
            const float bmq = ar[128 + iq], inter = ar[256 + iq], emq = ar[384 + iq];
            float qn = 0.f;
#pragma unroll
            for (int e = 0; e < 8; ++e) { qn += qv[e] * ar[512 + 8 * g + e]; qn += qv[8 + e] * ar[512 + 32 + 8 * g + e]; }
            qn += __shfl_xor(qn, 16); qn += __shfl_xor(qn, 32);
            bf16x8 qs[2];
            { float t8[8];
#pragma unroll
              for (int e = 0; e < 8; ++e) t8[e] = qv[e] * inter;
              qs[0] = __builtin_bit_cast(bf16x8, pack8f(t8));
#pragma unroll
              for (int e = 0; e < 8; ++e) t8[e] = qv[8 + e] * inter;
              qs[1] = __builtin_bit_cast(bf16x8, pack8f(t8)); }
            f32x4 acc[8];
            const LAS char* lsd = ls + dr * 17408;
#pragma unroll
            for (int d = 0; d < 8; ++d) { acc[d] = (f32x4){0.f, 0.f, 0.f, 0.f};
#pragma unroll
                for (int ks = 0; ks < 2; ++ks) { const int rb = (32 * ks + 8 * g + q4) * OVS + (16 * d + 4 * p4) * 2;
                    acc[d] = MFMA16(cat44(trread(lsd + rb), trread(lsd + rb + 4 * OVS)), qs[ks], acc[d]); } }
            float psum = 0.f;
            const int jlo = dr == 0 ? 0 : (wave >> 1), jhi = dr == 0 ? (wave >> 1) : 3;
            for (int jp = jlo; jp <= jhi; ++jp) {
                float pv[8];
#pragma unroll
                for (int jj = 0; jj < 2; ++jj) { const int jb = 2 * jp + jj;
                    const LAS char* kp = lk + (16 * jb + fr) * SKS + 8 * g * 2;
                    f32x4 st = MFMA16(*(const LAS bf16x8*)kp, qf[0], ((f32x4){0.f, 0.f, 0.f, 0.f})); st = MFMA16(*(const LAS bf16x8*)(kp + 64), qf[1], st);
                    const f32x4 av = *(const LAS f32x4*)(ar + 16 * jb + 4 * g);
#pragma unroll
                    for (int e = 0; e < 4; ++e) { const int j = 16 * jb + 4 * g + e; const bool valid = dr == 0 ? (j <= iq) : (j >= iq);
                        const float wgt = valid ? __expf(bmq + av[e]) : 0.f; const float pe = wgt * st[e]; pv[jj * 4 + e] = pe; psum += pe; } }
                const bf16x8 pf = __builtin_bit_cast(bf16x8, pack8f(pv));
#pragma unroll
                for (int d = 0; d < 8; ++d) { const int rb0 = (32 * jp + 4 * g + q4) * OVS + (16 * d + 4 * p4) * 2;
                    acc[d] = MFMA16(cat44(trread(lv + rb0), trread(lv + rb0 + 16 * OVS)), pf, acc[d]); }
            }
            psum += __shfl_xor(psum, 16); psum += __shfl_xor(psum, 32);
            const float den = inter * qn + psum;
            const float hs = 1.0f / fmaxf(fabsf(den), emq);
#pragma unroll
            for (int d = 0; d < 8; ++d) hsum[d] = hsum[d] + acc[d] * hs;
        }
        float ss = 0.f;
#pragma unroll
        for (int d = 0; d < 8; ++d) ss += (hsum[d][0] * hsum[d][0] + hsum[d][1] * hsum[d][1]) + (hsum[d][2] * hsum[d][2] + hsum[d][3] * hsum[d][3]);
        ss += __shfl_xor(ss, 16); ss += __shfl_xor(ss, 32);
        const float rstd = rsqrtf(ss * (1.f / 128.f) + EPS);
#pragma unroll
        for (int d = 0; d < 8; ++d) { const int col = h * 128 + 16 * d + 4 * g;
            const f32x4 ng = *(const f32x4*)(normg + col); const u32x2 ow = cow[d];
            const float o0 = bflo(ow.x), o1 = bfhi(ow.x), o2 = bflo(ow.y), o3 = bfhi(ow.y);
            u32x2 w; w.x = pk2(hsum[d][0] * rstd * ng[0] * fast_sig(o0), hsum[d][1] * rstd * ng[1] * fast_sig(o1));
            w.y = pk2(hsum[d][2] * rstd * ng[2] * fast_sig(o2), hsum[d][3] * rstd * ng[3] * fast_sig(o3));
            *(u32x2*)(HN + (size_t)tq * D + col) = w; }
        __syncthreads();
    }
}

#define XB_TMO      128
#define XB_XCNT(j)  (256  + 64 * (j))
#define XB_XSUB(j)  (1280 + 64 * (j))
#define XB_XGEN(j)  (2304 + 64 * (j))
#define XB_TOP      3328
#define XB_TOPGEN   3392
#define XCD_BAR_WORDS 3456
#define XB_SPIN_CAP (1u << 18)

__device__ __forceinline__ unsigned xb_ld(unsigned* p)              { return __hip_atomic_load(p, __ATOMIC_RELAXED, __HIP_MEMORY_SCOPE_AGENT); }
__device__ __forceinline__ unsigned xb_add(unsigned* p, unsigned v) { return __hip_atomic_fetch_add(p, v, __ATOMIC_RELAXED, __HIP_MEMORY_SCOPE_AGENT); }
__device__ __forceinline__ unsigned xb_xcc_id() { return (unsigned)__builtin_amdgcn_s_getreg((3 << 11) | 20) & 0xFu; }
#define XB_SPIN(cond, bar) do { unsigned _sp = 0; while (cond) { __builtin_amdgcn_s_sleep(1); \
    if ((++_sp & 255u) == 0u) { if (xb_ld(&(bar)[XB_TMO])) break; if (_sp > XB_SPIN_CAP) { atomicAdd(&(bar)[XB_TMO], 1u); break; } } } } while (0)

struct XcdBarrier {
    unsigned* bar; unsigned x;
    volatile LAS unsigned* st;
};

__device__ __forceinline__ XcdBarrier xcd_barrier_post(unsigned* bar, volatile LAS unsigned* st) {
    XcdBarrier b; b.bar = bar; b.x = xb_xcc_id(); b.st = st;
    if (threadIdx.x == 0) (void)xb_add(&bar[XB_XCNT(b.x)], 1u);
    return b;
}
__device__ __forceinline__ void xcd_barrier_complete(unsigned* bar, unsigned x, unsigned& nloc, unsigned& nx) {
    const unsigned G = gridDim.x * gridDim.y * gridDim.z;
    unsigned sum, cnt, mine, sp = 0u;
    for (;;) {
        sum = 0u; cnt = 0u; mine = 0u;
#pragma unroll
        for (unsigned j = 0; j < 16; ++j) { const unsigned c = xb_ld(&bar[XB_XCNT(j)]); sum += c; cnt += (c > 0u) ? 1u : 0u; mine = (j == x) ? c : mine; }
        if (sum == G) break;
        __builtin_amdgcn_s_sleep(1);
        if ((++sp & 255u) == 0u) { if (xb_ld(&bar[XB_TMO])) break; if (sp > XB_SPIN_CAP) { atomicAdd(&bar[XB_TMO], 1u); break; } }
    }
    nloc = mine > 0u ? mine : 1u; nx = cnt > 0u ? cnt : 1u;
}

__device__ __forceinline__ void xcd_barrier(const XcdBarrier& b) {
    asm volatile("s_waitcnt vmcnt(0)" ::: "memory");
    __syncthreads();
    if (threadIdx.x == 0) {
        unsigned* bar = b.bar;
        __builtin_amdgcn_s_waitcnt(0);
        unsigned nloc = b.st[0], nx = b.st[1];
        if (nloc == 0u) { xcd_barrier_complete(bar, b.x, nloc, nx); b.st[0] = nloc; b.st[1] = nx; }
        const unsigned old = xb_add(&bar[XB_XSUB(b.x)], 1u);
        const unsigned gen = old / nloc;
        if (old + 1u == (gen + 1u) * nloc) {
            __builtin_amdgcn_fence(__ATOMIC_RELEASE, "agent");
            asm volatile("s_waitcnt vmcnt(0)" ::: "memory");
            const unsigned og = xb_add(&bar[XB_TOP], 1u);
            const unsigned tg = og / nx;
            if (og + 1u == (tg + 1u) * nx) xb_add(&bar[XB_TOPGEN], 1u);
            else XB_SPIN(xb_ld(&bar[XB_TOPGEN]) == tg, bar);
            __builtin_amdgcn_fence(__ATOMIC_ACQUIRE, "agent");
            xb_add(&bar[XB_XGEN(b.x)], 1u);
            asm volatile("s_waitcnt vmcnt(0)" ::: "memory");
        } else {
            XB_SPIN(xb_ld(&bar[XB_XGEN(b.x)]) == gen, bar);
            __builtin_amdgcn_fence(__ATOMIC_ACQUIRE, "agent");
            asm volatile("s_waitcnt vmcnt(0)" ::: "memory");
        }
    }
    __syncthreads();
}

__global__ void __launch_bounds__(NTHR) fwd_megakernel(Params p) {
    extern __shared__ __attribute__((aligned(16))) unsigned char lds_raw[];
    LAS unsigned char* lds = (LAS unsigned char*)lds_raw;
    cg::grid_group grid = cg::this_grid();
    const int tid = threadIdx.x, lane = tid & 63, wave = __builtin_amdgcn_readfirstlane(tid >> 6);
    unsigned char* ws = p.ws;
    float* mod = (float*)(ws + WS_MOD);
    bf16* BUFA = (bf16*)(ws + WS_BUFA); bf16* XSA = (bf16*)(ws + WS_XS); bf16* XSB = (bf16*)(ws + WS_XS + 68 * MiB);     bf16* QKV = (bf16*)(ws + WS_QKV);
    float* GATES = (float*)(ws + WS_GATES); bf16* CTXQK = (bf16*)(ws + WS_CTXQK); float* NPREV = (float*)(ws + WS_NPREV); float* MPREV = (float*)(ws + WS_MPREV);
    bf16* QKP = (bf16*)p.out;
    bf16* SPREV = (bf16*)((unsigned char*)p.out + 64 * MiB);
    const float* x_in = p.in[0]; const float* ctx_in = p.in[2] - (size_t)MLAT * D;
    const int lo = p.ph_lo, hi = p.ph_hi;
    if (tid < 4) ((LAS unsigned*)(lds + LDS_XB_OFF))[tid] = 0u;
    __syncthreads();
    const XcdBarrier xbar = xcd_barrier_post((unsigned*)(ws + WS_BAR), (volatile LAS unsigned*)(lds + LDS_XB_OFF));
    const int G = gridDim.x, bx = blockIdx.x;
#define RUN(k) (lo <= (k) && (k) < hi)
#define NREP(k) ((((REPMASK) >> (k)) & 1) ? 2 : 1)
#define SIDE(units) const int ex_ = (units) % G; const bool idle_ = ex_ == 0 || bx >= ex_; const int rank_ = ex_ == 0 ? bx : bx - ex_, nblk_ = ex_ == 0 ? G : G - ex_;
#define SYNC(k) do { if (RUN(k) && (k) + 1 < hi) { if (hi > 1000) grid.sync(); else xcd_barrier(xbar); } } while (0)

    if (RUN(0)) for (int rp = 0; rp < NREP(0); ++rp) phase_prologue(p, lds, tid, lane, wave);
    SYNC(0);
    float* RSS = (float*)(ws + WS_RSS); const float* SHW = (const float*)(ws + WS_SHW); const float* GM = (const float*)(ws + WS_GM); const float* GMI = GM + 3 * 9216;
    bf16* AOUT = (bf16*)p.out;
    if (RUN(1)) { phase_aux(p, lds, tid, lane, wave); phase_norm(x_in, ctx_in, p.in[6], mod, 0, 1024, MT, BUFA, lane, wave); }
    SYNC(1);
    if (RUN(2)) { pg8::Gemm g{BUFA, (const bf16*)(ws + WS_W_ABIN), MT, NAB, D}; pg8::StaticOrder S; S.init(MT, NAB, G, bx); pg8::EpiStoreGLU E{QKV, LDQ0};
        pg8::gemm_phase<pg8::EpiStoreGLU, pg8::StaticOrder, true, true>(lds, g, S, E);
        SIDE((MT / 256) * (NAB / 256)); if (idle_) side_weights(p, 0, rank_, nblk_, lds, tid, lane, wave); }
    SYNC(2);
    if (RUN(4)) { shw_compute(p, 0, bx, G, lds, tid, lane, wave);
        for (int rp = 0; rp < NREP(20); ++rp) phase_conv(QKV, p.in[15], p.in[16], p.in[17], p.in[18], BUFA, lds, tid, lane, wave);
        for (int rp = 0; rp < NREP(4); ++rp) phase_attn(QKV, p.in[14], p.in[12], p.in[13], BUFA, lds, lane, wave); }
    SYNC(4);
    if (RUN(5)) { pg8::Gemm g{BUFA, (const bf16*)(ws + WS_W_ABOUT), MT, D, D}; pg8::StaticOrder S; S.init(MT, D, G, bx); pg8::EpiResid2<false> E{x_in, ctx_in, nullptr, mod + 2048, GM, AOUT, RSS};
        pg8::gemm_phase<pg8::EpiResid2<false>, pg8::StaticOrder, true, true>(lds, g, S, E);
        SIDE((MT / 256) * (D / 256)); if (idle_) { side_weights(p, 1, rank_, nblk_, lds, tid, lane, wave); side_weights(p, 2, rank_, nblk_, lds, tid, lane, wave); } }
    SYNC(5);
    if (RUN(7)) { pg8::Gemm g{AOUT, (const bf16*)(ws + WS_W_GU0), MT, 2 * DFF, D}; pg8::StaticOrder S; S.init(MT, 2 * DFF, G, bx); pg8::EpiSwiGLU2 E{QKV, DFF, RSS, SHW, 2 * DFF};
        pg8::gemm_phase<pg8::EpiSwiGLU2, pg8::StaticOrder, true, true>(lds, g, S, E);
        SIDE((MT / 256) * (2 * DFF / 256)); if (idle_) shw_compute(p, 1, rank_, nblk_, lds, tid, lane, wave); }
    SYNC(7);
    const float* mod1 = mod + 9 * 6144;
    if (G == 256) {
        if (RUN(8)) { pg8::Gemm g{QKV, (const bf16*)(ws + WS_W_DN0), MT, D, DFF}; pg8::StaticOrder S; S.init(MLAT, D, G, bx); pg8::EpiResid2<true> E{AOUT, AOUT, GMI, mod + 5120, GM + 9216, XSB, RSS + MT};
            pg8::gemm_phase<pg8::EpiResid2<true>, pg8::StaticOrder, true, true>(lds, g, S, E); }
        SYNC(8);
        if (RUN(9)) {
            if (bx < 32) { pg8::Gemm g{QKV, (const bf16*)(ws + WS_W_DN0), MT, D, DFF}; pg8::OneUnit S{128 + (bx >> 2), bx & 3, 1}; pg8::EpiResid2<true> E{AOUT, AOUT, GMI, mod + 5120, GM + 9216, XSB, RSS + MT};
                pg8::gemm_phase<pg8::EpiResid2<true>, pg8::OneUnit, true, true>(lds, g, S, E); }
            else { pg8::Gemm g{XSB, (const bf16*)(ws + WS_W_MLIN), MT, NMLP, D}; pg8::XcdPanels S{(bx - 32) & 7, (bx - 32) >> 3, 28, 8, 8, 0, 0, NMLP / 256};
                pg8::EpiMlIn2 E{QKV, GATES, p.in[23], RSS + MT, SHW + 9 * 5632};
                pg8::gemm_phase<pg8::EpiMlIn2, pg8::XcdPanels, true, true>(lds, g, S, E); }
        }
        SYNC(9);
        if (RUN(10)) { pg8::Gemm g{XSB, (const bf16*)(ws + WS_W_MLIN), MT, NMLP, D}; pg8::XcdPanels S{bx & 7, bx >> 3, 32, 9, 8, 64, 128, NMLP / 256};
            pg8::EpiMlIn2 E{QKV, GATES, p.in[23], RSS + MT, SHW + 9 * 5632};
            pg8::gemm_phase<pg8::EpiMlIn2, pg8::XcdPanels, true, true>(lds, g, S, E); }
        SYNC(10);
    } else {
    if (RUN(8)) { pg8::Gemm g{QKV, (const bf16*)(ws + WS_W_DN0), MT, D, DFF}; pg8::StaticOrder S; S.init(MT, D, G, bx); pg8::EpiResid2<true> E{AOUT, AOUT, GMI, mod + 5120, GM + 9216, XSB, RSS + MT};
        pg8::gemm_phase<pg8::EpiResid2<true>, pg8::StaticOrder, true, true>(lds, g, S, E); }
    SYNC(8);
    if (RUN(10)) { pg8::Gemm g{XSB, (const bf16*)(ws + WS_W_MLIN), MT, NMLP, D}; pg8::StaticOrder S; S.init(MT, NMLP, G, bx); pg8::EpiMlIn2 E{QKV, GATES, p.in[23], RSS + MT, SHW + 9 * 5632};
        pg8::gemm_phase<pg8::EpiMlIn2, pg8::StaticOrder, true, true>(lds, g, S, E); }
    SYNC(10);
    }
    if (RUN(11)) shw_compute(p, 2, bx, G, lds, tid, lane, wave);
    if (RUN(11)) for (int rp = 0; rp < NREP(11); ++rp) phase_mlprep(QKV, p.in[21], p.in[22], QKP, CTXQK, lane, wave);
    SYNC(11);
    if (RUN(12)) for (int rp = 0; rp < NREP(12); ++rp) phase_mlscan(QKV, QKP, CTXQK, GATES, SPREV, NPREV, MPREV, lds, tid, lane, wave);
    SYNC(12);
    if (RUN(13)) for (int rp = 0; rp < NREP(13); ++rp) phase_mlout(QKV, QKP, GATES, SPREV, NPREV, MPREV, p.in[24], BUFA, lds, tid, lane, wave);
    SYNC(13);
    if (RUN(14)) { pg8::Gemm g{BUFA, (const bf16*)(ws + WS_W_MLOUT), MLAT, D, D}; pg8::StaticOrder S; S.init(MLAT, D, G, bx); pg8::EpiResid2<true> E{XSB, XSB, GMI + 9216, mod1 + 2048, GM + 2 * 9216, XSA, RSS + 2 * MT};
        pg8::gemm_phase<pg8::EpiResid2<true>, pg8::StaticOrder, true, true>(lds, g, S, E); }
    SYNC(14);
    if (RUN(16)) { pg8::Gemm g{XSA, (const bf16*)(ws + WS_W_GU1), MLAT, 2 * DFF, D}; pg8::StaticOrder S; S.init(MLAT, 2 * DFF, G, bx); pg8::EpiSwiGLU2 E{QKV, DFF, RSS + 2 * MT, SHW + 9 * 5632 + 9 * 3328, 2 * DFF};
        pg8::gemm_phase<pg8::EpiSwiGLU2, pg8::StaticOrder, true, true>(lds, g, S, E); }
    SYNC(16);
    if (RUN(17)) { pg8::Gemm g{QKV, (const bf16*)(ws + WS_W_DN1), MLAT, D, DFF}; pg8::StaticOrder S; S.init(MLAT, D, G, bx); pg8::EpiResid E{XSA, XSA, GMI + 2 * 9216, p.out, mod1 + 5120};
        pg8::gemm_phase<pg8::EpiResid, pg8::StaticOrder, true, true>(lds, g, S, E); }
#undef RUN
#undef SYNC
}

extern "C" void kernel_launch(void* const* d_in, const int* in_sizes, int n_in, void* d_out, int out_size, void* d_ws, size_t ws_size, hipStream_t stream) {
    static int grid = 0;
    if (grid == 0) {
        if (n_in != 26 || out_size != MLAT * D || ws_size < WS_END) { fprintf(stderr, "kernel_launch: unexpected shapes (n_in %d out %d ws %zu)\n", n_in, out_size, ws_size); grid = -1; return; }
        int dev = 0, cus = 0, per_cu = 0;
        hipGetDevice(&dev); hipDeviceGetAttribute(&cus, hipDeviceAttributeMultiprocessorCount, dev);
        hipFuncSetAttribute((const void*)fwd_megakernel, hipFuncAttributeMaxDynamicSharedMemorySize, LDS_BYTES);
        hipOccupancyMaxActiveBlocksPerMultiprocessor(&per_cu, (const void*)fwd_megakernel, NTHR, LDS_BYTES);
        if (per_cu < 1) { fprintf(stderr, "kernel_launch: occupancy query says %d blocks per CU\n", per_cu); per_cu = 1; }
        (void)hipGetLastError();
        grid = cus * per_cu;
    }
    if (grid < 0) return;
    if (hipMemsetAsync((char*)d_ws + WS_BAR, 0, WS_BAR_BYTES, stream) != hipSuccess) { fprintf(stderr, "kernel_launch: memset of barrier words failed\n"); return; }
    Params p{};
    for (int i = 0; i < 26; ++i) p.in[i] = (const float*)d_in[i];
    p.out = (float*)d_out; p.ws = (unsigned char*)d_ws; p.ph_lo = 0; p.ph_hi = 18; p.rep = REPMASK;
    void* args[] = {&p};
    hipError_t e = hipLaunchCooperativeKernel((const void*)fwd_megakernel, dim3(grid), dim3(NTHR), args, LDS_BYTES, stream);
    if (e != hipSuccess) fprintf(stderr, "cooperative launch failed: %s (grid %d)\n", hipGetErrorString(e), grid);
}
```

Measured before the change: 2.128 ms.

## Stage normalized context K/V in LDS for attention and reload pointers from kernarg

The neighbourhood attention now stages the 256 context keys (RMS-normalized once) and values per batch/head into shared LDS, so the context loop reads them from LDS instead of re-loading and re-normalizing them from global memory in every wave. The local and context key loops are split into separate loops. Kernel-argument pointers are re-read from the kernarg segment at each use rather than held in live registers across the megakernel, which lowers scalar/vector register pressure. This needs more LDS for the staged context and adds scalar loads wherever a pointer is used.

After: 2.109 ms (median of 2 runs). About the same (-0.9%).

```diff
diff --git a/kernel.hip b/kernel.hip
--- a/kernel.hip
+++ b/kernel.hip
@@ -431,6 +431,8 @@
 struct Params {
     const float* in[26]; float* out; unsigned char* ws; int ph_lo, ph_hi; int rep, pad;
 };
+typedef const float* const __attribute__((address_space(4)))* kin_ptr_t;
+__device__ __forceinline__ kin_ptr_t kin() { kin_ptr_t q = (kin_ptr_t)__builtin_amdgcn_kernarg_segment_ptr(); asm volatile("" : "+s"(q)); return q; }
 
 __device__ __forceinline__ void transpose_matrix(const float* W, int K, int N, bf16* WT, int kind, LAS float* scr, int gw, int NGW, int lane, int& start) {
     const int nblk = N / 32, items = nblk * (K / 64);
@@ -460,16 +462,16 @@
     const int gw = blockIdx.x * NWAVES + wave, NGW = gridDim.x * NWAVES;
     LAS float* scr = (LAS float*)(lds + wave * 8704);
     int start = 0;
-    transpose_matrix(p.in[11], D, NAB, (bf16*)(ws + WS_W_ABIN), 3, scr, gw, NGW, lane, start);
+    transpose_matrix(kin()[11], D, NAB, (bf16*)(ws + WS_W_ABIN), 3, scr, gw, NGW, lane, start);
     __syncthreads();
     LAS float* sv = (LAS float*)lds;
     LAS float* part = (LAS float*)(lds + 40960);
-    for (int i = tid; i < 9 * 1024; i += NTHR) { const float c = i < 8192 ? p.in[1][i] : p.in[3][i - 8192]; sv[i] = silu_f(c); }
+    for (int i = tid; i < 9 * 1024; i += NTHR) { const float c = i < 8192 ? kin()[1][i] : kin()[3][i - 8192]; sv[i] = silu_f(c); }
     __syncthreads();
     float* mod = (float*)(ws + WS_MOD);
     for (int item = blockIdx.x; item < 192; item += gridDim.x) {
         const int l = item / 96, cgp = item % 96, col = cgp * 64 + lane;
-        const float* W = p.in[4] + (size_t)l * D * 6144 + col;
+        const float* W = kin()[4] + (size_t)l * D * 6144 + col;
         float a[9];
 #pragma unroll
         for (int b = 0; b < 9; ++b) a[b] = 0.f;
@@ -483,7 +485,7 @@
         for (int i = tid; i < 576; i += NTHR) { const int b = i >> 6, ln = i & 63; float s = 0.f;
 #pragma unroll
             for (int w = 0; w < 8; ++w) s += part[(w * 9 + b) * 64 + ln];
-            mod[(size_t)(l * 9 + b) * 6144 + cgp * 64 + ln] = s + p.in[5][l * 6144 + cgp * 64 + ln]; }
+            mod[(size_t)(l * 9 + b) * 6144 + cgp * 64 + ln] = s + kin()[5][l * 6144 + cgp * 64 + ln]; }
         __syncthreads();
     }
 }
@@ -496,7 +498,7 @@
     float* rss = (float*)(ws + WS_RSS); for (int i = gt; i < 3 * MT; i += NGT) rss[i] = 0.f;
     float* gm = (float*)(ws + WS_GM);
     for (int i = gt; i < 3 * 9 * 1024; i += NGT) { const int s = i / 9216, r = i % 9216, bb = r >> 10, k = r & 1023;
-        const float* ng = s == 1 ? p.in[6] + D : (s == 0 ? p.in[7] : p.in[7] + D); const int l = s == 0 ? 0 : 1; const int sc_off = s == 1 ? 1024 : 4096;
+        const float* ng = s == 1 ? kin()[6] + D : (s == 0 ? kin()[7] : kin()[7] + D); const int l = s == 0 ? 0 : 1; const int sc_off = s == 1 ? 1024 : 4096;
         const float gmv_ = ng[k] * (1.0f + mod[(size_t)(l * 9 + bb) * 6144 + sc_off + k]); gm[i] = gmv_; gm[3 * 9216 + i] = fabsf(gmv_) > 1e-30f ? 1.0f / gmv_ : 0.f; }
     __syncthreads();
 }
@@ -534,19 +536,19 @@
     LAS float* scr = (LAS float*)(lds + wave * 8704);
     int start = 0;
     if (set == 0) {
-        transpose_matrix(p.in[19], D, D, (bf16*)(ws + WS_W_ABOUT), 0, scr, gw, NGW, lane, start);
-        transpose_matrix(p.in[8], D, DFF, (bf16*)(ws + WS_W_GU0), 1, scr, gw, NGW, lane, start);
-        transpose_matrix(p.in[9], D, DFF, (bf16*)(ws + WS_W_GU0), 2, scr, gw, NGW, lane, start);
+        transpose_matrix(kin()[19], D, D, (bf16*)(ws + WS_W_ABOUT), 0, scr, gw, NGW, lane, start);
+        transpose_matrix(kin()[8], D, DFF, (bf16*)(ws + WS_W_GU0), 1, scr, gw, NGW, lane, start);
+        transpose_matrix(kin()[9], D, DFF, (bf16*)(ws + WS_W_GU0), 2, scr, gw, NGW, lane, start);
     } else if (set == 1) {
-        transpose_matrix(p.in[10], DFF, D, (bf16*)(ws + WS_W_DN0), 0, scr, gw, NGW, lane, start);
-        transpose_matrix(p.in[20], D, NML, (bf16*)(ws + WS_W_MLIN), 0, scr, gw, NGW, lane, start);
+        transpose_matrix(kin()[10], DFF, D, (bf16*)(ws + WS_W_DN0), 0, scr, gw, NGW, lane, start);
+        transpose_matrix(kin()[20], D, NML, (bf16*)(ws + WS_W_MLIN), 0, scr, gw, NGW, lane, start);
         u32x4* z = (u32x4*)(ws + WS_W_MLIN + (size_t)NML * D * 2); const int n16 = (NMLP - NML) * D * 2 / 16;
         for (int i = rank * NTHR + tid; i < n16; i += nblk * NTHR) z[i] = (u32x4){0u, 0u, 0u, 0u};
     } else {
-        transpose_matrix(p.in[25], D, D, (bf16*)(ws + WS_W_MLOUT), 0, scr, gw, NGW, lane, start);
-        transpose_matrix(p.in[8] + (size_t)D * DFF, D, DFF, (bf16*)(ws + WS_W_GU1), 1, scr, gw, NGW, lane, start);
-        transpose_matrix(p.in[9] + (size_t)D * DFF, D, DFF, (bf16*)(ws + WS_W_GU1), 2, scr, gw, NGW, lane, start);
-        transpose_matrix(p.in[10] + (size_t)DFF * D, DFF, D, (bf16*)(ws + WS_W_DN1), 0, scr, gw, NGW, lane, start);
+        transpose_matrix(kin()[25], D, D, (bf16*)(ws + WS_W_MLOUT), 0, scr, gw, NGW, lane, start);
+        transpose_matrix(kin()[8] + (size_t)D * DFF, D, DFF, (bf16*)(ws + WS_W_GU1), 1, scr, gw, NGW, lane, start);
+        transpose_matrix(kin()[9] + (size_t)D * DFF, D, DFF, (bf16*)(ws + WS_W_GU1), 2, scr, gw, NGW, lane, start);
+        transpose_matrix(kin()[10] + (size_t)DFF * D, DFF, D, (bf16*)(ws + WS_W_DN1), 0, scr, gw, NGW, lane, start);
     }
     __syncthreads();
 }
@@ -643,7 +645,7 @@
 
 constexpr int AVS = 144;
 template <int NQR>
-__device__ __forceinline__ void attn_wave(const bf16* QKV, int tq0, int h, int krlo, int nkr, int tkloc0, int tkctx0, const LAS float* rpbh, int rbase, int qc0, int kc0, bf16* ATT, LAS char* vl, int lane, const LAS float* gqk) {
+__device__ __forceinline__ void attn_wave(const bf16* QKV, int tq0, int h, int krlo, int nkr, int tkloc0, const LAS char* ck, const LAS char* cv, const LAS float* rpbh, int rbase, int qc0, int kc0, bf16* ATT, LAS char* vl, int lane, const LAS float* gqk) {
     const int fr = lane & 15, g = lane >> 4, q4 = (lane & 15) >> 2, p4 = lane & 3;
     bf16x8 qf[NQR][2]; f32x4 oacc[NQR][4]; float lrun[NQR]; int r0q[NQR];
     const float sref = __builtin_bit_cast(float, __builtin_amdgcn_readfirstlane(__builtin_bit_cast(int, gqk[64])));
@@ -661,104 +663,135 @@
         for (int c = 0; c < 4; ++c) oacc[qr][c] = (f32x4){0.f, 0.f, 0.f, 0.f};
         lrun[qr] = 0.f; r0q[qr] = min(max(rbase + qr - 4, 0), 56);
     }
-    const int ns = nkr + 8;
     const int qcol = qc0 + fr; const int lo = min(max(qcol - 8, 0), 48);
-    bf16x8 kf[4]; u32x4 vv[4];
-    {
-        const int tk0 = nkr > 0 ? tkloc0 : tkctx0;
-        const bf16* kp = QKV + (size_t)(tk0 + fr) * LDQ0 + 512 + h * 64 + 8 * g;
-        kf[0] = *(const bf16x8*)kp; kf[1] = *(const bf16x8*)(kp + 32); kf[2] = *(const bf16x8*)(kp + 16 * LDQ0); kf[3] = *(const bf16x8*)(kp + 16 * LDQ0 + 32);
-#pragma unroll
-        for (int i = 0; i < 4; ++i) { const int c = lane + 64 * i; vv[i] = *(const u32x4*)(QKV + (size_t)(tk0 + (c >> 3)) * LDQ0 + 1024 + h * 64 + (c & 7) * 8); }
-    }
-    for (int s = 0; s < ns; ++s) {
-        bf16x8 kn[4]; u32x4 vn[4];
-        if (s + 1 < ns) {
-            const int tk0 = (s + 1) < nkr ? tkloc0 + (s + 1) * 64 : tkctx0 + (s + 1 - nkr) * 32;
-            const bf16* kp = QKV + (size_t)(tk0 + fr) * LDQ0 + 512 + h * 64 + 8 * g;
-            kn[0] = *(const bf16x8*)kp; kn[1] = *(const bf16x8*)(kp + 32); kn[2] = *(const bf16x8*)(kp + 16 * LDQ0); kn[3] = *(const bf16x8*)(kp + 16 * LDQ0 + 32);
-#pragma unroll
-            for (int i = 0; i < 4; ++i) { const int c = lane + 64 * i; vn[i] = *(const u32x4*)(QKV + (size_t)(tk0 + (c >> 3)) * LDQ0 + 1024 + h * 64 + (c & 7) * 8); }
-        } else {
-#pragma unroll
-            for (int i = 0; i < 4; ++i) { kn[i] = kf[i]; vn[i] = vv[i]; }
-        }
-#pragma unroll
-        for (int i = 0; i < 4; ++i) { const int c = lane + 64 * i; *(LAS u32x4*)(vl + (c >> 3) * AVS + (c & 7) * 16) = vv[i]; }
-        asm volatile("s_waitcnt lgkmcnt(0)" ::: "memory");
+#define ATT_QR_BODY(LOCAL, KR) \
+    _Pragma("unroll") for (int qr = 0; qr < NQR; ++qr) { \
+        if (!(LOCAL) || ((KR) >= r0q[qr] && (KR) < r0q[qr] + 8)) { \
+            f32x4 st[2]; \
+            _Pragma("unroll") for (int jb = 0; jb < 2; ++jb) { st[jb] = MFMA16(kf[2 * jb], qf[qr][0], ((f32x4){0.f, 0.f, 0.f, 0.f})); st[jb] = MFMA16(kf[2 * jb + 1], qf[qr][1], st[jb]); } \
+            float ps = 0.f; float pv[8]; \
+            if (LOCAL) { const LAS float* rrow = rpbh + ((KR) - (rbase + qr) + 7) * 31; \
+                _Pragma("unroll") for (int jb = 0; jb < 2; ++jb) _Pragma("unroll") for (int e = 0; e < 4; ++e) { const int kcol = kc0 + 16 * jb + 4 * g + e; const bool valid = (kcol >= lo) && (kcol < lo + 16); \
+                    const int rel = min(max(kcol - qcol + 15, 0), 30); const float bv = valid ? rrow[rel] : -1e30f; \
+                    const float pe = __builtin_amdgcn_exp2f(st[jb][e] + bv); pv[jb * 4 + e] = pe; ps += pe; } \
+            } else { \
+                _Pragma("unroll") for (int jb = 0; jb < 2; ++jb) _Pragma("unroll") for (int e = 0; e < 4; ++e) { const float pe = __builtin_amdgcn_exp2f(st[jb][e] - sref); pv[jb * 4 + e] = pe; ps += pe; } \
+            } \
+            lrun[qr] += ps; \
+            const bf16x8 pf = __builtin_bit_cast(bf16x8, pack8f(pv)); \
+            _Pragma("unroll") for (int c = 0; c < 4; ++c) oacc[qr][c] = MFMA16(vfr[c], pf, oacc[qr][c]); \
+        } }
+    if (nkr > 0) {
+        bf16x8 kf[4]; u32x4 vv[4];
+        {
+            const bf16* kp = QKV + (size_t)(tkloc0 + fr) * LDQ0 + 512 + h * 64 + 8 * g;
+            kf[0] = *(const bf16x8*)kp; kf[1] = *(const bf16x8*)(kp + 32); kf[2] = *(const bf16x8*)(kp + 16 * LDQ0); kf[3] = *(const bf16x8*)(kp + 16 * LDQ0 + 32);
+#pragma unroll
+            for (int i = 0; i < 4; ++i) { const int c = lane + 64 * i; vv[i] = *(const u32x4*)(QKV + (size_t)(tkloc0 + (c >> 3)) * LDQ0 + 1024 + h * 64 + (c & 7) * 8); }
+        }
+#pragma unroll 1
+        for (int s = 0; s < nkr; ++s) {
+            bf16x8 kn[4]; u32x4 vn[4];
+            if (s + 1 < nkr) {
+                const int tk0 = tkloc0 + (s + 1) * 64;
+                const bf16* kp = QKV + (size_t)(tk0 + fr) * LDQ0 + 512 + h * 64 + 8 * g;
+                kn[0] = *(const bf16x8*)kp; kn[1] = *(const bf16x8*)(kp + 32); kn[2] = *(const bf16x8*)(kp + 16 * LDQ0); kn[3] = *(const bf16x8*)(kp + 16 * LDQ0 + 32);
+#pragma unroll
+                for (int i = 0; i < 4; ++i) { const int c = lane + 64 * i; vn[i] = *(const u32x4*)(QKV + (size_t)(tk0 + (c >> 3)) * LDQ0 + 1024 + h * 64 + (c & 7) * 8); }
+            } else {
+#pragma unroll
+                for (int i = 0; i < 4; ++i) { kn[i] = (bf16x8){0, 0, 0, 0, 0, 0, 0, 0}; vn[i] = (u32x4){0u, 0u, 0u, 0u}; }
+            }
+#pragma unroll
+            for (int i = 0; i < 4; ++i) { const int c = lane + 64 * i; *(LAS u32x4*)(vl + (c >> 3) * AVS + (c & 7) * 16) = vv[i]; }
+            asm volatile("s_waitcnt lgkmcnt(0)" ::: "memory");
+            bf16x8 vfr[4];
+#pragma unroll
+            for (int c = 0; c < 4; ++c) vfr[c] = cat44(trread(vl + (4 * g + q4) * AVS + (16 * c + 4 * p4) * 2), trread(vl + (16 + 4 * g + q4) * AVS + (16 * c + 4 * p4) * 2));
+            asm volatile("s_waitcnt lgkmcnt(0)" ::: "memory");
+            const int kr = krlo + s;
+#pragma unroll
+            for (int jb = 0; jb < 2; ++jb) { float a8[8], b8[8]; unpack8(__builtin_bit_cast(u32x4, kf[2 * jb]), a8); unpack8(__builtin_bit_cast(u32x4, kf[2 * jb + 1]), b8); float ss = 0.f;
+#pragma unroll
+                for (int e = 0; e < 8; ++e) ss += a8[e] * a8[e] + b8[e] * b8[e];
+                ss += __shfl_xor(ss, 16); ss += __shfl_xor(ss, 32); const float rk = rsqrtf(ss * (1.f / 64.f) + EPS);
+#pragma unroll
+                for (int e = 0; e < 8; ++e) { a8[e] *= rk; b8[e] *= rk; }
+                kf[2 * jb] = __builtin_bit_cast(bf16x8, pack8f(a8)); kf[2 * jb + 1] = __builtin_bit_cast(bf16x8, pack8f(b8));
+                if (jb == 0) asm volatile("" : "+v"(kf[2]), "+v"(kf[3]) : "v"(kf[0]), "v"(kf[1]));
+            }
+            ATT_QR_BODY(true, kr)
+#pragma unroll
+            for (int i = 0; i < 4; ++i) { kf[i] = kn[i]; vv[i] = vn[i]; }
+        }
+    }
+    int lane2 = lane; asm volatile("" : "+v"(lane2));
+    const int fr2 = lane2 & 15, g2 = lane2 >> 4, q42 = (lane2 & 15) >> 2, p42 = lane2 & 3;
+#pragma unroll 1
+    for (int s = 0; s < 8; ++s) {
+        const LAS char* kb = ck + (32 * s + fr2) * AVS + 16 * g2; const LAS char* vb = cv + 32 * s * AVS;
+        bf16x8 kf[4];
+        kf[0] = *(const LAS bf16x8*)kb; kf[1] = *(const LAS bf16x8*)(kb + 64); kf[2] = *(const LAS bf16x8*)(kb + 16 * AVS); kf[3] = *(const LAS bf16x8*)(kb + 16 * AVS + 64);
         bf16x8 vfr[4];
 #pragma unroll
-        for (int c = 0; c < 4; ++c) vfr[c] = cat44(trread(vl + (4 * g + q4) * AVS + (16 * c + 4 * p4) * 2), trread(vl + (16 + 4 * g + q4) * AVS + (16 * c + 4 * p4) * 2));
-        asm volatile("s_waitcnt lgkmcnt(0)" ::: "memory");
-        const bool local = s < nkr; const int kr = krlo + s;
-#pragma unroll
-        for (int jb = 0; jb < 2; ++jb) { float a8[8], b8[8]; unpack8(__builtin_bit_cast(u32x4, kf[2 * jb]), a8); unpack8(__builtin_bit_cast(u32x4, kf[2 * jb + 1]), b8); float ss = 0.f;
-#pragma unroll
-            for (int e = 0; e < 8; ++e) ss += a8[e] * a8[e] + b8[e] * b8[e];
-            ss += __shfl_xor(ss, 16); ss += __shfl_xor(ss, 32); const float rk = rsqrtf(ss * (1.f / 64.f) + EPS);
-#pragma unroll
-            for (int e = 0; e < 8; ++e) { a8[e] *= rk; b8[e] *= rk; }
-            kf[2 * jb] = __builtin_bit_cast(bf16x8, pack8f(a8)); kf[2 * jb + 1] = __builtin_bit_cast(bf16x8, pack8f(b8)); }
-#pragma unroll
-        for (int qr = 0; qr < NQR; ++qr) {
-            if (!local || (kr >= r0q[qr] && kr < r0q[qr] + 8)) {
-                f32x4 st[2];
-#pragma unroll
-                for (int jb = 0; jb < 2; ++jb) { st[jb] = MFMA16(kf[2 * jb], qf[qr][0], ((f32x4){0.f, 0.f, 0.f, 0.f})); st[jb] = MFMA16(kf[2 * jb + 1], qf[qr][1], st[jb]); }
-                float ps = 0.f; float pv[8];
-                if (local) {
-                    const LAS float* rrow = rpbh + (kr - (rbase + qr) + 7) * 31;
-#pragma unroll
-                    for (int jb = 0; jb < 2; ++jb)
-#pragma unroll
-                        for (int e = 0; e < 4; ++e) { const int kcol = kc0 + 16 * jb + 4 * g + e; const bool valid = (kcol >= lo) && (kcol < lo + 16);
-                            const int rel = min(max(kcol - qcol + 15, 0), 30); const float bv = valid ? rrow[rel] : -1e30f;
-                            const float pe = __builtin_amdgcn_exp2f(st[jb][e] + bv); pv[jb * 4 + e] = pe; ps += pe; }
-                } else {
-#pragma unroll
-                    for (int jb = 0; jb < 2; ++jb)
-#pragma unroll
-                        for (int e = 0; e < 4; ++e) { const float pe = __builtin_amdgcn_exp2f(st[jb][e] - sref); pv[jb * 4 + e] = pe; ps += pe; }
-                }
-                lrun[qr] += ps;
-                const bf16x8 pf = __builtin_bit_cast(bf16x8, pack8f(pv));
-#pragma unroll
-                for (int c = 0; c < 4; ++c) oacc[qr][c] = MFMA16(vfr[c], pf, oacc[qr][c]);
-            }
-        }
-#pragma unroll
-        for (int i = 0; i < 4; ++i) { kf[i] = kn[i]; vv[i] = vn[i]; }
-    }
+        for (int c = 0; c < 4; ++c) vfr[c] = cat44(trread(vb + (4 * g2 + q42) * AVS + (16 * c + 4 * p42) * 2), trread(vb + (16 + 4 * g2 + q42) * AVS + (16 * c + 4 * p42) * 2));
+        ATT_QR_BODY(false, 0)
+    }
+#undef ATT_QR_BODY
 #pragma unroll
     for (int qr = 0; qr < NQR; ++qr) {
         float lt = lrun[qr]; lt += __shfl_xor(lt, 16); lt += __shfl_xor(lt, 32);
         const float inv = 1.0f / lt;
-        bf16* op = ATT + (size_t)(tq0 + 64 * qr + fr) * D + h * 64 + 4 * g;
+        bf16* op = ATT + (size_t)(tq0 + 64 * qr + fr2) * D + h * 64 + 4 * g2;
 #pragma unroll
         for (int c = 0; c < 4; ++c) { u32x2 w; w.x = pk2(oacc[qr][c][0] * inv, oacc[qr][c][1] * inv); w.y = pk2(oacc[qr][c][2] * inv, oacc[qr][c][3] * inv); *(u32x2*)(op + 16 * c) = w; }
     }
 }
 
+__device__ __forceinline__ void attn_stage_ctx(const bf16* QKV, int b, int h, LAS char* ck, LAS char* cv, int tid) {
+#pragma unroll
+    for (int i = 0; i < 4; ++i) { const int id = tid + 512 * i; const int key = id >> 3, dc = id & 7;
+        const bf16* rp = QKV + (size_t)(MLAT + b * NCTX + key) * LDQ0 + h * 64 + dc * 8;
+        float f[8]; unpack8(*(const u32x4*)(rp + 512), f); float ss = 0.f;
+#pragma unroll
+        for (int e = 0; e < 8; ++e) ss += f[e] * f[e];
+        ss += __shfl_xor(ss, 1); ss += __shfl_xor(ss, 2); ss += __shfl_xor(ss, 4);
+        const float rk = rsqrtf(ss * (1.f / 64.f) + EPS);
+#pragma unroll
+        for (int e = 0; e < 8; ++e) f[e] *= rk;
+        *(LAS u32x4*)(ck + key * AVS + dc * 16) = pack8f(f);
+        *(LAS u32x4*)(cv + key * AVS + dc * 16) = *(const u32x4*)(rp + 1024); }
+}
+
 __device__ __forceinline__ void phase_attn(const bf16* QKV, const float* rpb, const float* qg, const float* kg, bf16* ATT, LAS unsigned char* lds, int lane, int wave) {
-    const int gw = blockIdx.x * NWAVES + wave, NGW = gridDim.x * NWAVES;
     LAS char* vl = (LAS char*)lds + wave * 4608;
-    LAS float* rpbl = (LAS float*)(lds + 40960);
-    LAS float* gqk = (LAS float*)(lds + 57344);
+    LAS char* ck = (LAS char*)lds + 36864; LAS char* cv = (LAS char*)lds + 73728;
+    LAS float* rpbl = (LAS float*)(lds + 110592);
+    LAS float* gqk = (LAS float*)(lds + 126976);
     if (threadIdx.x < 64) { const float gv = qg[threadIdx.x] * kg[threadIdx.x] * (0.125f * 1.44269504f); gqk[threadIdx.x] = gv;
         const float bnd = 64.0f * wave_max(fabsf(gv)); if (threadIdx.x == 0) gqk[64] = bnd; }
     __syncthreads();
     { const float bnd = gqk[64]; for (int i = threadIdx.x; i < 8 * 15 * 31; i += NTHR) rpbl[i] = rpb[i] * 1.44269504f - bnd; }
-    __syncthreads();
-    for (int item = gw; item < 4096; item += NGW) {
-        const int cgp = item & 3, h = (item >> 2) & 7, rg = (item >> 5) & 15, b = item >> 9;
+    for (int item = blockIdx.x; item < 512; item += gridDim.x) {
+        const int h = item & 7, rgp = (item >> 3) & 7, b = item >> 6;
+        __syncthreads();
+        { int lane_i = lane; asm volatile("" : "+v"(lane_i)); attn_stage_ctx(QKV, b, h, ck, cv, wave * 64 + lane_i); }
+        __syncthreads();
+        const int cgp = wave & 3, rg = 2 * rgp + (wave >> 2);
         const int rbase = 4 * rg; const int krlo = min(max(rbase - 4, 0), 56); const int krhi = min(max(rbase + 3 - 4, 0), 56) + 8;
         const int kc0 = cgp == 0 ? 0 : (cgp == 1 ? 8 : (cgp == 2 ? 24 : 32));
-        attn_wave<4>(QKV, b * TL + rbase * 64 + 16 * cgp, h, krlo, krhi - krlo, b * TL + krlo * 64 + kc0, MLAT + b * NCTX, rpbl + h * 15 * 31, rbase, 16 * cgp, kc0, ATT, vl, lane, gqk);
-    }
-    for (int item = (gw + NGW / 2) % NGW; item < 1024; item += NGW) {
-        const int qg = item & 15, h = (item >> 4) & 7, b = item >> 7;
-        attn_wave<1>(QKV, MLAT + b * NCTX + 16 * qg, h, 0, 0, 0, MLAT + b * NCTX, rpbl, 0, 0, 0, ATT, vl, lane, gqk);
-    }
+        attn_wave<4>(QKV, b * TL + rbase * 64 + 16 * cgp, h, krlo, krhi - krlo, b * TL + krlo * 64 + kc0, ck, cv, rpbl + h * 15 * 31, rbase, 16 * cgp, kc0, ATT, vl, lane, gqk);
+    }
+    { int lane_b = lane; asm volatile("" : "+v"(lane_b)); lane = lane_b; }
+    for (int item = ((int)blockIdx.x + (int)gridDim.x / 2) % (int)gridDim.x; item < 64; item += gridDim.x) {
+        const int h = item & 7, b = item >> 3;
+        __syncthreads();
+        { int lane_i = lane; asm volatile("" : "+v"(lane_i)); attn_stage_ctx(QKV, b, h, ck, cv, wave * 64 + lane_i); }
+        __syncthreads();
+#pragma unroll 1
+        for (int k = 0; k < 2; ++k) attn_wave<1>(QKV, MLAT + b * NCTX + 16 * (wave + 8 * k), h, 0, 0, 0, ck, cv, rpbl, 0, 0, 0, ATT, vl, lane, gqk);
+    }
+    __syncthreads();
 }
 
 __device__ __forceinline__ void phase_mlprep(const bf16* __restrict__ QKVO, const float* __restrict__ cw, const float* __restrict__ cb, bf16* __restrict__ QKP, bf16* __restrict__ CTXQK, int lane, int wave) {
@@ -1100,13 +1133,22 @@
     LAS unsigned char* lds = (LAS unsigned char*)lds_raw;
     cg::grid_group grid = cg::this_grid();
     const int tid = threadIdx.x, lane = tid & 63, wave = __builtin_amdgcn_readfirstlane(tid >> 6);
-    unsigned char* ws = p.ws;
-    float* mod = (float*)(ws + WS_MOD);
-    bf16* BUFA = (bf16*)(ws + WS_BUFA); bf16* XSA = (bf16*)(ws + WS_XS); bf16* XSB = (bf16*)(ws + WS_XS + 68 * MiB);     bf16* QKV = (bf16*)(ws + WS_QKV);
-    float* GATES = (float*)(ws + WS_GATES); bf16* CTXQK = (bf16*)(ws + WS_CTXQK); float* NPREV = (float*)(ws + WS_NPREV); float* MPREV = (float*)(ws + WS_MPREV);
-    bf16* QKP = (bf16*)p.out;
-    bf16* SPREV = (bf16*)((unsigned char*)p.out + 64 * MiB);
-    const float* x_in = p.in[0]; const float* ctx_in = p.in[2] - (size_t)MLAT * D;
+#define KWS ((unsigned char*)((const unsigned char* const __attribute__((address_space(4)))*)kin())[27])
+#define KOUT ((unsigned char*)((const unsigned char* const __attribute__((address_space(4)))*)kin())[26])
+#define ws KWS
+#define mod ((float*)(KWS + WS_MOD))
+#define BUFA ((bf16*)(KWS + WS_BUFA))
+#define XSA ((bf16*)(KWS + WS_XS))
+#define XSB ((bf16*)(KWS + WS_XS + 68 * MiB))
+#define QKV ((bf16*)(KWS + WS_QKV))
+#define GATES ((float*)(KWS + WS_GATES))
+#define CTXQK ((bf16*)(KWS + WS_CTXQK))
+#define NPREV ((float*)(KWS + WS_NPREV))
+#define MPREV ((float*)(KWS + WS_MPREV))
+#define QKP ((bf16*)KOUT)
+#define SPREV ((bf16*)(KOUT + 64 * MiB))
+#define x_in (kin()[0])
+#define ctx_in (kin()[2] - (size_t)MLAT * D)
     const int lo = p.ph_lo, hi = p.ph_hi;
     if (tid < 4) ((LAS unsigned*)(lds + LDS_XB_OFF))[tid] = 0u;
     __syncthreads();
@@ -1119,17 +1161,20 @@
 
     if (RUN(0)) for (int rp = 0; rp < NREP(0); ++rp) phase_prologue(p, lds, tid, lane, wave);
     SYNC(0);
-    float* RSS = (float*)(ws + WS_RSS); const float* SHW = (const float*)(ws + WS_SHW); const float* GM = (const float*)(ws + WS_GM); const float* GMI = GM + 3 * 9216;
-    bf16* AOUT = (bf16*)p.out;
-    if (RUN(1)) { phase_aux(p, lds, tid, lane, wave); phase_norm(x_in, ctx_in, p.in[6], mod, 0, 1024, MT, BUFA, lane, wave); }
+#define RSS ((float*)(KWS + WS_RSS))
+#define SHW ((const float*)(KWS + WS_SHW))
+#define GM ((const float*)(KWS + WS_GM))
+#define GMI (GM + 3 * 9216)
+#define AOUT ((bf16*)KOUT)
+    if (RUN(1)) { phase_aux(p, lds, tid, lane, wave); phase_norm(x_in, ctx_in, kin()[6], mod, 0, 1024, MT, BUFA, lane, wave); }
     SYNC(1);
     if (RUN(2)) { pg8::Gemm g{BUFA, (const bf16*)(ws + WS_W_ABIN), MT, NAB, D}; pg8::StaticOrder S; S.init(MT, NAB, G, bx); pg8::EpiStoreGLU E{QKV, LDQ0};
         pg8::gemm_phase<pg8::EpiStoreGLU, pg8::StaticOrder, true, true>(lds, g, S, E);
         SIDE((MT / 256) * (NAB / 256)); if (idle_) side_weights(p, 0, rank_, nblk_, lds, tid, lane, wave); }
     SYNC(2);
     if (RUN(4)) { shw_compute(p, 0, bx, G, lds, tid, lane, wave);
-        for (int rp = 0; rp < NREP(20); ++rp) phase_conv(QKV, p.in[15], p.in[16], p.in[17], p.in[18], BUFA, lds, tid, lane, wave);
-        for (int rp = 0; rp < NREP(4); ++rp) phase_attn(QKV, p.in[14], p.in[12], p.in[13], BUFA, lds, lane, wave); }
+        for (int rp = 0; rp < NREP(20); ++rp) phase_conv(QKV, kin()[15], kin()[16], kin()[17], kin()[18], BUFA, lds, tid, lane, wave);
+        for (int rp = 0; rp < NREP(4); ++rp) phase_attn(QKV, kin()[14], kin()[12], kin()[13], BUFA, lds, lane, wave); }
     SYNC(4);
     if (RUN(5)) { pg8::Gemm g{BUFA, (const bf16*)(ws + WS_W_ABOUT), MT, D, D}; pg8::StaticOrder S; S.init(MT, D, G, bx); pg8::EpiResid2<false> E{x_in, ctx_in, nullptr, mod + 2048, GM, AOUT, RSS};
         pg8::gemm_phase<pg8::EpiResid2<false>, pg8::StaticOrder, true, true>(lds, g, S, E);
@@ -1139,7 +1184,7 @@
         pg8::gemm_phase<pg8::EpiSwiGLU2, pg8::StaticOrder, true, true>(lds, g, S, E);
         SIDE((MT / 256) * (2 * DFF / 256)); if (idle_) shw_compute(p, 1, rank_, nblk_, lds, tid, lane, wave); }
     SYNC(7);
-    const float* mod1 = mod + 9 * 6144;
+#define mod1 (mod + 9 * 6144)
     if (G == 256) {
         if (RUN(8)) { pg8::Gemm g{QKV, (const bf16*)(ws + WS_W_DN0), MT, D, DFF}; pg8::StaticOrder S; S.init(MLAT, D, G, bx); pg8::EpiResid2<true> E{AOUT, AOUT, GMI, mod + 5120, GM + 9216, XSB, RSS + MT};
             pg8::gemm_phase<pg8::EpiResid2<true>, pg8::StaticOrder, true, true>(lds, g, S, E); }
@@ -1148,28 +1193,28 @@
             if (bx < 32) { pg8::Gemm g{QKV, (const bf16*)(ws + WS_W_DN0), MT, D, DFF}; pg8::OneUnit S{128 + (bx >> 2), bx & 3, 1}; pg8::EpiResid2<true> E{AOUT, AOUT, GMI, mod + 5120, GM + 9216, XSB, RSS + MT};
                 pg8::gemm_phase<pg8::EpiResid2<true>, pg8::OneUnit, true, true>(lds, g, S, E); }
             else { pg8::Gemm g{XSB, (const bf16*)(ws + WS_W_MLIN), MT, NMLP, D}; pg8::XcdPanels S{(bx - 32) & 7, (bx - 32) >> 3, 28, 8, 8, 0, 0, NMLP / 256};
-                pg8::EpiMlIn2 E{QKV, GATES, p.in[23], RSS + MT, SHW + 9 * 5632};
+                pg8::EpiMlIn2 E{QKV, GATES, kin()[23], RSS + MT, SHW + 9 * 5632};
                 pg8::gemm_phase<pg8::EpiMlIn2, pg8::XcdPanels, true, true>(lds, g, S, E); }
         }
         SYNC(9);
         if (RUN(10)) { pg8::Gemm g{XSB, (const bf16*)(ws + WS_W_MLIN), MT, NMLP, D}; pg8::XcdPanels S{bx & 7, bx >> 3, 32, 9, 8, 64, 128, NMLP / 256};
-            pg8::EpiMlIn2 E{QKV, GATES, p.in[23], RSS + MT, SHW + 9 * 5632};
+            pg8::EpiMlIn2 E{QKV, GATES, kin()[23], RSS + MT, SHW + 9 * 5632};
             pg8::gemm_phase<pg8::EpiMlIn2, pg8::XcdPanels, true, true>(lds, g, S, E); }
         SYNC(10);
     } else {
     if (RUN(8)) { pg8::Gemm g{QKV, (const bf16*)(ws + WS_W_DN0), MT, D, DFF}; pg8::StaticOrder S; S.init(MT, D, G, bx); pg8::EpiResid2<true> E{AOUT, AOUT, GMI, mod + 5120, GM + 9216, XSB, RSS + MT};
         pg8::gemm_phase<pg8::EpiResid2<true>, pg8::StaticOrder, true, true>(lds, g, S, E); }
     SYNC(8);
-    if (RUN(10)) { pg8::Gemm g{XSB, (const bf16*)(ws + WS_W_MLIN), MT, NMLP, D}; pg8::StaticOrder S; S.init(MT, NMLP, G, bx); pg8::EpiMlIn2 E{QKV, GATES, p.in[23], RSS + MT, SHW + 9 * 5632};
+    if (RUN(10)) { pg8::Gemm g{XSB, (const bf16*)(ws + WS_W_MLIN), MT, NMLP, D}; pg8::StaticOrder S; S.init(MT, NMLP, G, bx); pg8::EpiMlIn2 E{QKV, GATES, kin()[23], RSS + MT, SHW + 9 * 5632};
         pg8::gemm_phase<pg8::EpiMlIn2, pg8::StaticOrder, true, true>(lds, g, S, E); }
     SYNC(10);
     }
     if (RUN(11)) shw_compute(p, 2, bx, G, lds, tid, lane, wave);
-    if (RUN(11)) for (int rp = 0; rp < NREP(11); ++rp) phase_mlprep(QKV, p.in[21], p.in[22], QKP, CTXQK, lane, wave);
+    if (RUN(11)) for (int rp = 0; rp < NREP(11); ++rp) phase_mlprep(QKV, kin()[21], kin()[22], QKP, CTXQK, lane, wave);
     SYNC(11);
     if (RUN(12)) for (int rp = 0; rp < NREP(12); ++rp) phase_mlscan(QKV, QKP, CTXQK, GATES, SPREV, NPREV, MPREV, lds, tid, lane, wave);
     SYNC(12);
-    if (RUN(13)) for (int rp = 0; rp < NREP(13); ++rp) phase_mlout(QKV, QKP, GATES, SPREV, NPREV, MPREV, p.in[24], BUFA, lds, tid, lane, wave);
+    if (RUN(13)) for (int rp = 0; rp < NREP(13); ++rp) phase_mlout(QKV, QKP, GATES, SPREV, NPREV, MPREV, kin()[24], BUFA, lds, tid, lane, wave);
     SYNC(13);
     if (RUN(14)) { pg8::Gemm g{BUFA, (const bf16*)(ws + WS_W_MLOUT), MLAT, D, D}; pg8::StaticOrder S; S.init(MLAT, D, G, bx); pg8::EpiResid2<true> E{XSB, XSB, GMI + 9216, mod1 + 2048, GM + 2 * 9216, XSA, RSS + 2 * MT};
         pg8::gemm_phase<pg8::EpiResid2<true>, pg8::StaticOrder, true, true>(lds, g, S, E); }
@@ -1177,10 +1222,32 @@
     if (RUN(16)) { pg8::Gemm g{XSA, (const bf16*)(ws + WS_W_GU1), MLAT, 2 * DFF, D}; pg8::StaticOrder S; S.init(MLAT, 2 * DFF, G, bx); pg8::EpiSwiGLU2 E{QKV, DFF, RSS + 2 * MT, SHW + 9 * 5632 + 9 * 3328, 2 * DFF};
         pg8::gemm_phase<pg8::EpiSwiGLU2, pg8::StaticOrder, true, true>(lds, g, S, E); }
     SYNC(16);
-    if (RUN(17)) { pg8::Gemm g{QKV, (const bf16*)(ws + WS_W_DN1), MLAT, D, DFF}; pg8::StaticOrder S; S.init(MLAT, D, G, bx); pg8::EpiResid E{XSA, XSA, GMI + 2 * 9216, p.out, mod1 + 5120};
+    if (RUN(17)) { pg8::Gemm g{QKV, (const bf16*)(ws + WS_W_DN1), MLAT, D, DFF}; pg8::StaticOrder S; S.init(MLAT, D, G, bx); pg8::EpiResid E{XSA, XSA, GMI + 2 * 9216, (float*)KOUT, mod1 + 5120};
         pg8::gemm_phase<pg8::EpiResid, pg8::StaticOrder, true, true>(lds, g, S, E); }
 #undef RUN
 #undef SYNC
+#undef ws
+#undef mod
+#undef BUFA
+#undef XSA
+#undef XSB
+#undef QKV
+#undef GATES
+#undef CTXQK
+#undef NPREV
+#undef MPREV
+#undef QKP
+#undef SPREV
+#undef x_in
+#undef ctx_in
+#undef RSS
+#undef SHW
+#undef GM
+#undef GMI
+#undef AOUT
+#undef mod1
+#undef KWS
+#undef KOUT
 }
 
 extern "C" void kernel_launch(void* const* d_in, const int* in_sizes, int n_in, void* d_out, int out_size, void* d_ws, size_t ws_size, hipStream_t stream) {
```
